# Kernel tuning notes

Hardware: AMD Instinct MI355X
Metric: run time of the kernel (lower is better)

The kernel has to match this reference:

```python
"""Hybrid diffusion / flow-matching backbone layer over latent tokens with a context prefix.

Inputs:
  x      (BATCH, SEQ, D_MODEL)      noisy latent tokens, flattened grid (row = t // GRID_W, col = t % GRID_W)
  c      (BATCH, D_MODEL)           conditioning vector (timestep + pooled condition)
  ctx    (BATCH, CTX_LEN, D_MODEL)  context tokens (un-noised prefix of the same trunk)
  c_ctx  (D_MODEL,)                 learned constant modulation vector for context tokens
  + per-layer parameters (leading DEPTH axis).
Output:
  (BATCH, SEQ, D_MODEL) latent stream after DEPTH layers and a final RMSNorm.

Each layer: adaLN-modulated RMSNorm -> ONE combined input projection whose columns are split into
two parallel head groups (chunked gMLP spatial gating | 2-D neighbourhood attention with relative
position bias; latent queries also see all context keys in the same softmax) -> concatenation ->
ONE output projection -> gated residual; then adaLN-modulated RMSNorm -> gated MLP with a centred
depthwise convolution over positions -> gated residual.
"""
import jax, jax.numpy as jnp
from jax import lax

D_MODEL = 4096
BATCH = 1
SEQ = 8192
DEPTH = 1

GRID_W = 64
CTX_LEN = 256
CHUNK = 128
HEAD_DIM = 128
MIX_WIDTH = D_MODEL
A_WIDTH = MIX_WIDTH // 2
A_GROUPS = A_WIDTH // HEAD_DIM
NA_WIDTH = MIX_WIDTH - A_WIDTH
NA_HEADS = NA_WIDTH // HEAD_DIM
NA_KH = 8
NA_KW = 16
IN_COLS = 2 * A_WIDTH + 3 * NA_WIDTH
KV_START = 2 * A_WIDTH + NA_WIDTH
D_FF = 256 * ((8 * D_MODEL // 3 + 255) // 256)
CONV_W = 3
EPS = 1e-6


def rmsnorm(x, g):
    x32 = x.astype(jnp.float32)
    y = x32 * lax.rsqrt(jnp.mean(x32 * x32, axis=-1, keepdims=True) + EPS)
    return (y * g.astype(jnp.float32)).astype(x.dtype)


def layernorm(x, g, b):
    x32 = x.astype(jnp.float32)
    mu = jnp.mean(x32, axis=-1, keepdims=True)
    var = jnp.mean(jnp.square(x32 - mu), axis=-1, keepdims=True)
    y = (x32 - mu) * lax.rsqrt(var + EPS)
    return (y * g.astype(jnp.float32) + b.astype(jnp.float32)).astype(x.dtype)


def adaln_params(cvec, w, b):
    m = jax.nn.silu(cvec) @ w + b
    return jnp.split(m[:, None, :], 6, axis=-1)


def modulate(h, shift, scale):
    return h * (1 + scale) + shift


def chunk_gmlp(u, v, ln_g, ln_b, w_s, b_s):
    """gMLP spatial gating inside 128-position chunks (bidirectional, unmasked W_s).
    u, v: (B, N, A_WIDTH) with N a multiple of CHUNK; w_s (G, CHUNK, CHUNK); b_s (G, CHUNK)."""
    B, N, _ = u.shape
    u = jax.nn.gelu(u)
    v = layernorm(jax.nn.gelu(v), ln_g, ln_b)
    v = v.reshape(B, N // CHUNK, CHUNK, A_GROUPS, HEAD_DIM)
    s = jnp.einsum('gpq,bnqgd->bnpgd', w_s, v) + b_s.T[None, None, :, :, None]
    return u * s.reshape(B, N, A_WIDTH)


def neighbourhood_attention(q, k, v, k_ctx, v_ctx, rpb):
    """2-D neighbourhood attention over the latent grid; each query attends in one softmax to its
    clamped min(8,ROWS) x 16 grid window (with per-head relative position bias) plus all context keys.
    q, k, v: (B, N, H, Dh); k_ctx, v_ctx: (B, C, H, Dh); rpb: (H, 2*NA_KH-1, 2*NA_KW-1)."""
    B, N, H, Dh = q.shape
    rows = N // GRID_W
    kh = min(NA_KH, rows)
    scale = Dh ** -0.5
    r = jnp.arange(rows)
    r0 = jnp.clip(r - kh // 2, 0, rows - kh)
    band = r0[:, None] + jnp.arange(kh)
    qg = q.reshape(B, rows, GRID_W, H, Dh)
    kg = k.reshape(B, rows, GRID_W, H, Dh)[:, band]
    vg = v.reshape(B, rows, GRID_W, H, Dh)[:, band]
    col = jnp.arange(GRID_W)
    c0 = jnp.clip(col - NA_KW // 2, 0, GRID_W - NA_KW)
    col_in = (col[None, :] >= c0[:, None]) & (col[None, :] < c0[:, None] + NA_KW)
    dr_idx = band - r[:, None] + (NA_KH - 1)
    dc_idx = jnp.clip(col[None, :] - col[:, None], -(NA_KW - 1), NA_KW - 1) + (NA_KW - 1)
    bias = rpb[:, dr_idx[:, None, :, None], dc_idx[None, :, None, :]]
    s_loc = jnp.einsum('brqhd,brikhd->bhrqik', qg, kg).astype(jnp.float32) * scale
    s_loc = s_loc + bias[None].astype(jnp.float32)
    s_loc = jnp.where(col_in[:, None, :], s_loc, -jnp.inf)
    s_ctx = jnp.einsum('brqhd,bchd->bhrqc', qg, k_ctx).astype(jnp.float32) * scale
    n_loc = kh * GRID_W
    s = jnp.concatenate([s_loc.reshape(B, H, rows, GRID_W, n_loc), s_ctx], axis=-1)
    p = jax.nn.softmax(s, axis=-1).astype(v.dtype)
    p_loc = p[..., :n_loc].reshape(B, H, rows, GRID_W, kh, GRID_W)
    p_ctx = p[..., n_loc:]
    out = jnp.einsum('bhrqik,brikhd->brqhd', p_loc, vg) + jnp.einsum('bhrqc,bchd->brqhd', p_ctx, v_ctx)
    return out.reshape(B, N, H * Dh)


def context_attention(q, k, v):
    s = jnp.einsum('bqhd,bkhd->bhqk', q, k).astype(jnp.float32) * (q.shape[-1] ** -0.5)
    p = jax.nn.softmax(s, axis=-1).astype(v.dtype)
    B, C = q.shape[0], q.shape[1]
    return jnp.einsum('bhqk,bkhd->bqhd', p, v).reshape(B, C, -1)


def conv_ffn(h, w_up, conv_w, conv_b, w_down):
    """Gated MLP with a centred width-3 depthwise convolution over positions on the gate branch.
    h: (B, N, D); w_up (D, 2*D_FF); conv_w (CONV_W, D_FF); conv_b (D_FF,); w_down (D_FF, D)."""
    N = h.shape[1]
    a, g = jnp.split(h @ w_up, 2, axis=-1)
    pad = CONV_W // 2
    ap = jnp.pad(a, ((0, 0), (pad, pad), (0, 0)))
    a = conv_b + sum(ap[:, t:t + N] * conv_w[t] for t in range(CONV_W))
    return (jax.nn.silu(a) * g) @ w_down


def setup_inputs(seed: int = 0) -> dict:
    key = jax.random.key(seed)
    ks = jax.random.split(key, 22)
    f32 = jnp.float32

    def nrm(k, shape, s):
        return jax.random.normal(k, shape, f32) * s

    return {
        "x": nrm(ks[0], (BATCH, SEQ, D_MODEL), 1.0),
        "c": nrm(ks[1], (BATCH, D_MODEL), 1.0),
        "ctx": nrm(ks[2], (BATCH, CTX_LEN, D_MODEL), 1.0),
        "c_ctx": nrm(ks[3], (D_MODEL,), 1.0),
        "w_ada": nrm(ks[4], (DEPTH, D_MODEL, 6 * D_MODEL), D_MODEL ** -0.5),
        "b_ada": nrm(ks[5], (DEPTH, 6 * D_MODEL), 0.02),
        "g_norm1": 1.0 + nrm(ks[6], (DEPTH, D_MODEL), 0.02),
        "w_in": nrm(ks[7], (DEPTH, D_MODEL, IN_COLS), D_MODEL ** -0.5),
        "a_ln_g": 1.0 + nrm(ks[8], (DEPTH, A_WIDTH), 0.02),
        "a_ln_b": nrm(ks[9], (DEPTH, A_WIDTH), 0.02),
        "a_w_s": nrm(ks[10], (DEPTH, A_GROUPS, CHUNK, CHUNK), CHUNK ** -0.5),
        "a_b_s": 1.0 + nrm(ks[11], (DEPTH, A_GROUPS, CHUNK), 0.02),
        "na_rpb": nrm(ks[12], (DEPTH, NA_HEADS, 2 * NA_KH - 1, 2 * NA_KW - 1), 0.1),
        "w_out": nrm(ks[13], (DEPTH, MIX_WIDTH, D_MODEL), MIX_WIDTH ** -0.5),
        "g_norm2": 1.0 + nrm(ks[14], (DEPTH, D_MODEL), 0.02),
        "w_up": nrm(ks[15], (DEPTH, D_MODEL, 2 * D_FF), D_MODEL ** -0.5),
        "conv_w": nrm(ks[16], (DEPTH, CONV_W, D_FF), CONV_W ** -0.5),
        "conv_b": nrm(ks[17], (DEPTH, D_FF), 0.02),
        "w_down": nrm(ks[18], (DEPTH, D_FF, D_MODEL), D_FF ** -0.5),
        "g_final": 1.0 + nrm(ks[19], (D_MODEL,), 0.02),
    }


def reference(x, c, ctx, c_ctx, w_ada, b_ada, g_norm1, w_in, a_ln_g, a_ln_b, a_w_s, a_b_s,
              na_rpb, w_out, g_norm2, w_up, conv_w, conv_b, w_down, g_final):
    B, N, _ = x.shape
    for l in range(DEPTH):
        sh1, sc1, gt1, sh2, sc2, gt2 = adaln_params(c, w_ada[l], b_ada[l])
        csh1, csc1, cgt1, csh2, csc2, cgt2 = adaln_params(c_ctx[None], w_ada[l], b_ada[l])

        h = modulate(rmsnorm(x, g_norm1[l]), sh1, sc1)
        hc = modulate(rmsnorm(ctx, g_norm1[l]), csh1, csc1)
        u, v, q, k, va = jnp.split(h @ w_in[l], [A_WIDTH, 2 * A_WIDTH, 2 * A_WIDTH + NA_WIDTH,
                                                KV_START + NA_WIDTH], axis=-1)
        kc, vc = jnp.split(hc @ w_in[l][:, KV_START:], 2, axis=-1)
        C = ctx.shape[1]
        kc = kc.reshape(B, C, NA_HEADS, HEAD_DIM)
        vc = vc.reshape(B, C, NA_HEADS, HEAD_DIM)
        y_a = chunk_gmlp(u, v, a_ln_g[l], a_ln_b[l], a_w_s[l], a_b_s[l])
        y_b = neighbourhood_attention(q.reshape(B, N, NA_HEADS, HEAD_DIM),
                                      k.reshape(B, N, NA_HEADS, HEAD_DIM),
                                      va.reshape(B, N, NA_HEADS, HEAD_DIM), kc, vc, na_rpb[l])
        x_new = x + gt1 * (jnp.concatenate([y_a, y_b], axis=-1) @ w_out[l])

        h2 = modulate(rmsnorm(x_new, g_norm2[l]), sh2, sc2)
        x_new = x_new + gt2 * conv_ffn(h2, w_up[l], conv_w[l], conv_b[l], w_down[l])

        if l + 1 < DEPTH:
            uc, vgc, qc = jnp.split(hc @ w_in[l][:, :KV_START], [A_WIDTH, 2 * A_WIDTH], axis=-1)
            yc_a = chunk_gmlp(uc, vgc, a_ln_g[l], a_ln_b[l], a_w_s[l], a_b_s[l])
            yc_b = context_attention(qc.reshape(B, C, NA_HEADS, HEAD_DIM), kc, vc)
            ctx = ctx + cgt1 * (jnp.concatenate([yc_a, yc_b], axis=-1) @ w_out[l])
            hc2 = modulate(rmsnorm(ctx, g_norm2[l]), csh2, csc2)
            ctx = ctx + cgt2 * conv_ffn(hc2, w_up[l], conv_w[l], conv_b[l], w_down[l])
        x = x_new
    return rmsnorm(x, g_final)
```

## Files before the change

kernel.hip:

```cpp
#include <hip/hip_runtime.h>
#include <cstdio>
#include <cstdint>

#ifndef MK_N_LAUNCHES
#define MK_N_LAUNCHES 1
#endif

namespace pg8 {
#define PG8_LAS __attribute__((address_space(3)))
typedef unsigned short bf16_t;
typedef short bf16x8 __attribute__((ext_vector_type(8)));
typedef float f32x4 __attribute__((ext_vector_type(4)));
typedef unsigned u32x4 __attribute__((ext_vector_type(4)));
constexpr int BM = 256, BK = 64, HALF = 128, HTB = HALF * BK * 2  , STAGE_BYTES = 8 * HTB, NXCD = 8, WGM = 8;

__host__ __device__ __forceinline__ int lds_byte(int r, int c) { const int st = (r >> 4) * 2 + (c >> 5), rr = r & 15, cc = c & 31, ob = rr * 64 + cc * 2; return st * 1024 + (ob ^ (((ob >> 9) & 1) << 5)); }
__host__ __device__ __forceinline__ void stage_rc(int b, int& R, int& C) { const int st = b / 1024, sb = b % 1024, swz = sb ^ (((sb >> 9) & 1) << 5); R = (st >> 1) * 16 + swz / 64; C = (st & 1) * 32 + (swz % 64) / 2; }
__host__ __device__ __forceinline__ int perm32(int rho) { const int n = rho >> 4, i = rho & 15; return 8 * (i >> 2) + 4 * n + (i & 3); }

struct Unit { int pm, pn; };
struct Gemm { const bf16_t* A; const bf16_t* Bt; int M, N, K; };

struct StaticOrder {
    int nM, nN, nwg, G, c;
    __host__ __device__ void init(int M, int N, int G_, int c_) { nM = M / BM; nN = N / BM; nwg = nM * nN; G = G_; c = c_; }
    __host__ __device__ bool next(int i, Unit& u) const {
        const long L = (long)i * G + c; if (L >= nwg) return false;
        int wgid = (int)L; { const int q = nwg / NXCD, r = nwg % NXCD, xcd = wgid % NXCD, off = wgid / NXCD; wgid = (xcd < r ? xcd * (q + 1) : r * (q + 1) + (xcd - r) * q) + off; }
        const int nig = WGM * nN, gid = wgid / nig, fm = gid * WGM, gsz = (nM - fm) < WGM ? (nM - fm) : WGM;
        u.pm = fm + ((wgid % nig) % gsz); u.pn = (wgid % nig) / gsz; return true;
    }
    __device__ __forceinline__ void a_ready(const Unit&) const {}
    __device__ __forceinline__ void done(const Unit&) const {}
};

typedef float f32x2_t __attribute__((ext_vector_type(2))); typedef __bf16 bf16x2_t __attribute__((ext_vector_type(2)));
__device__ __forceinline__ unsigned cvtpk(float lo, float hi) { f32x2_t v = {lo, hi}; bf16x2_t b = __builtin_convertvector(v, bf16x2_t); return __builtin_bit_cast(unsigned, b); }
__device__ __forceinline__ float gelu_t(float x) { const float u = x * (1.0f + 0.044715f * x * x); const float e = __builtin_amdgcn_exp2f(-2.302208198f * u); return x * __builtin_amdgcn_rcpf(1.0f + e); }
__device__ __forceinline__ float silu_f(float x) { const float e = __builtin_amdgcn_exp2f(-1.4426950409f * x); return x * __builtin_amdgcn_rcpf(1.0f + e); }

struct EpiIn {
    static constexpr bool PERM = true, AFTER_DRAIN = false;
    bf16_t* base; size_t seg_stride; float* vst;
    __device__ __forceinline__ void operator()(const f32x4 (&acc)[2][2][4][2], const Unit& u, int wr, int wc, int fr, int fq) const {
        const int seg = u.pn >> 3, colt = (u.pn & 7) * BM;
        bf16_t* O = base + (size_t)seg * seg_stride;
        const int row0 = u.pm * BM + wr * 64 + fr, col0 = colt + wc * 32 + 8 * fq;
#pragma unroll
        for (int ai = 0; ai < 2; ++ai)
#pragma unroll
            for (int m = 0; m < 4; ++m) { const int row = row0 + ai * HALF + m * 16; bf16_t* rowp = O + (size_t)row * 2048 + col0; float s = 0.f, s2 = 0.f;
#pragma unroll
                for (int bj = 0; bj < 2; ++bj) { f32x4 v0 = acc[ai][bj][m][0], v1 = acc[ai][bj][m][1];
                    if (seg < 2) {
#pragma unroll
                        for (int j = 0; j < 4; ++j) { v0[j] = gelu_t(v0[j]); v1[j] = gelu_t(v1[j]); }
                    }
                    if (seg == 1) {
#pragma unroll
                        for (int j = 0; j < 4; ++j) { s += v0[j] + v1[j]; s2 += v0[j] * v0[j] + v1[j] * v1[j]; }
                    }
                    u32x4 w; w.x = cvtpk(v0[0], v0[1]); w.y = cvtpk(v0[2], v0[3]); w.z = cvtpk(v1[0], v1[1]); w.w = cvtpk(v1[2], v1[3]);
                    *(u32x4*)(rowp + bj * HALF) = w; }
                if (seg == 1) { s += __shfl_xor(s, 16); s += __shfl_xor(s, 32); s2 += __shfl_xor(s2, 16); s2 += __shfl_xor(s2, 32);
                    if (fq == 0) { f32x2_t pr = {s, s2}; *(f32x2_t*)(vst + ((size_t)row * 32 + (u.pn - 8) * 4 + wc) * 2) = pr; } }
            }
    }
};
struct EpiRes {
    static constexpr bool PERM = false, AFTER_DRAIN = false;
    const float* base; float* out; const float* gate;
    __device__ __forceinline__ void operator()(const f32x4 (&acc)[2][2][4][2], const Unit& u, int wr, int wc, int fr, int fq) const {
        const int row0 = u.pm * BM + wr * 64 + fr, col0 = u.pn * BM + wc * 32 + 4 * fq;
        f32x4 gv[2][2];
#pragma unroll
        for (int bj = 0; bj < 2; ++bj)
#pragma unroll
            for (int n = 0; n < 2; ++n) gv[bj][n] = *(const f32x4*)(gate + col0 + bj * HALF + n * 16);
#pragma unroll
        for (int ai = 0; ai < 2; ++ai) {
            f32x4 bs[4][2][2];
#pragma unroll
            for (int m = 0; m < 4; ++m) { const size_t off = (size_t)(row0 + ai * HALF + m * 16) * 4096 + col0;
#pragma unroll
                for (int bj = 0; bj < 2; ++bj)
#pragma unroll
                    for (int n = 0; n < 2; ++n) bs[m][bj][n] = *(const f32x4*)(base + off + bj * HALF + n * 16); }
#pragma unroll
            for (int m = 0; m < 4; ++m) { const size_t off = (size_t)(row0 + ai * HALF + m * 16) * 4096 + col0;
#pragma unroll
                for (int bj = 0; bj < 2; ++bj)
#pragma unroll
                    for (int n = 0; n < 2; ++n) *(f32x4*)(out + off + bj * HALF + n * 16) = bs[m][bj][n] + gv[bj][n] * acc[ai][bj][m][n]; }
            asm volatile("" ::: "memory"); }
    }
};
template <int CTRL> __device__ __forceinline__ float dppf(float x) { return __builtin_bit_cast(float, __builtin_amdgcn_update_dpp(0, __builtin_bit_cast(int, x), CTRL, 0xf, 0xf, false)); }
struct EpiUpConv {
    static constexpr bool PERM = true, AFTER_DRAIN = false;
    bf16_t* ACT; float* HALO; const float* cw; const float* cb; int ld; int nrows;
    __device__ __forceinline__ void operator()(const f32x4 (&acc)[2][2][4][2], const Unit& u, int wr, int wc, int fr, int fq) const {
        const int ch0 = u.pn * HALF + wc * 32 + 8 * fq;
        float w0[8], w1[8], w2[8], bb[8];
#pragma unroll
        for (int h4 = 0; h4 < 2; ++h4) { const f32x4 a = *(const f32x4*)(cw + ch0 + 4 * h4), b = *(const f32x4*)(cw + ld + ch0 + 4 * h4), c = *(const f32x4*)(cw + 2 * ld + ch0 + 4 * h4), d = *(const f32x4*)(cb + ch0 + 4 * h4);
#pragma unroll
            for (int j = 0; j < 4; ++j) { w0[4 * h4 + j] = a[j]; w1[4 * h4 + j] = b[j]; w2[4 * h4 + j] = c[j]; bb[4 * h4 + j] = d[j]; } }
#pragma unroll
        for (int ai = 0; ai < 2; ++ai) { const int Rb = u.pm * BM + ai * HALF + wr * 64;
#pragma unroll
            for (int m = 0; m < 4; ++m) { float t[8], y[8];
#pragma unroll
                for (int c = 0; c < 8; ++c) { const int n = c >> 2, j = c & 3;
                    const float a = acc[ai][0][m][n][j];
                    const float am = m > 0 ? acc[ai][0][m > 0 ? m - 1 : 0][n][j] : 0.f, ap = m < 3 ? acc[ai][0][m < 3 ? m + 1 : 3][n][j] : 0.f;
                    const float prev = dppf<0x121>(fr == 15 ? am : a);
                    const float next = dppf<0x12F>(fr == 0 ? ap : a);
                    t[c] = bb[c] + w0[c] * prev + w1[c] * a + w2[c] * next;
                    y[c] = silu_f(t[c]) * acc[ai][1][m][n][j]; }
                const int row = Rb + 16 * m + fr;
                u32x4 w; w.x = cvtpk(y[0], y[1]); w.y = cvtpk(y[2], y[3]); w.z = cvtpk(y[4], y[5]); w.w = cvtpk(y[6], y[7]);
                *(u32x4*)(ACT + (size_t)row * ld + ch0) = w;
                if (m == 0 || m == 3) { const bool up = (m == 3);
                    const int R = up ? Rb + 64 : Rb;
                    if (fr == (up ? 15 : 0) && R != 0 && R != nrows) { float* hp = HALO + ((size_t)((R >> 6) * 2 + (up ? 0 : 1)) * 3) * ld + ch0;
#pragma unroll
                        for (int h4 = 0; h4 < 2; ++h4) { const f32x4 pv = {t[4 * h4], t[4 * h4 + 1], t[4 * h4 + 2], t[4 * h4 + 3]};
                            *(f32x4*)(hp + 4 * h4) = pv; *(f32x4*)(hp + ld + 4 * h4) = acc[ai][1][m][h4]; *(f32x4*)(hp + 2 * ld + 4 * h4) = acc[ai][0][m][h4]; } } }
            } }
    }
};

template <class Epi, class Sched, bool ALIGN_EPI = false, bool SP2 = false>
__device__ __forceinline__ void gemm_phase(PG8_LAS unsigned char* lds, const Gemm g, const Sched& S, const Epi& E) {
    const int tid = threadIdx.x, wid = __builtin_amdgcn_readfirstlane(tid >> 6), lane = tid & 63, wr = wid >> 2, wc = wid & 3, fr = lane & 15, fq = lane >> 4;
    const int K = g.K, nt = K / BK;
    unsigned voffA[2], voffB[2];
#pragma unroll
    for (int i = 0; i < 2; ++i) { int R, C; stage_rc(tid * 16 + i * 8192, R, C); const int Rb = Epi::PERM ? ((R & ~31) + perm32(R & 31)) : R;
        voffA[i] = (unsigned)(R * K + C) * 2u; voffB[i] = (unsigned)(Rb * K + C) * 2u; }
    const size_t kstep = (size_t)(BK * 2);
    const size_t hstep = (size_t)HALF * K * 2;
    const size_t tstep = 2 * hstep;
    const unsigned ldsw = (unsigned)wid * 1024u;
    const int aoff = lds_byte(wr * 64 + fr, fq * 8), boff = lds_byte(wc * 32 + fr, fq * 8);
#define PG8_SA(b, h) (((b) * 2 + (h)) * HTB)
#define PG8_SB(b, h) ((4 + (b) * 2 + (h)) * HTB)
#define PG8_STAGE(bufoff, gbase, voff) do { _Pragma("unroll") for (int _i = 0; _i < 2; ++_i) \
        __builtin_amdgcn_global_load_lds((const unsigned*)((const char*)(gbase) + (voff)[_i]), (PG8_LAS unsigned*)(lds + (bufoff) + ldsw + _i * 8192), 16, 0, 0); } while (0)
#define PG8_LDA(dst, b, h) do { _Pragma("unroll") for (int m = 0; m < 4; ++m) _Pragma("unroll") for (int k = 0; k < 2; ++k) dst[m][k] = *(const PG8_LAS bf16x8*)(lds + PG8_SA(b, h) + aoff + m * 2048 + k * 1024); } while (0)
#define PG8_LDB(dst, b, h) do { _Pragma("unroll") for (int n = 0; n < 2; ++n) _Pragma("unroll") for (int k = 0; k < 2; ++k) dst[n][k] = *(const PG8_LAS bf16x8*)(lds + PG8_SB(b, h) + boff + n * 2048 + k * 1024); } while (0)
#define PG8_MMA(ai, bj, At, Bt) do { __builtin_amdgcn_s_setprio(1); _Pragma("unroll") for (int m = 0; m < 4; ++m) _Pragma("unroll") for (int n = 0; n < 2; ++n) _Pragma("unroll") for (int k = 0; k < 2; ++k) \
        acc[ai][bj][m][n] = __builtin_amdgcn_mfma_f32_16x16x32_bf16(Bt[n][k], At[m][k], acc[ai][bj][m][n], 0, 0, 0); __builtin_amdgcn_s_setprio(0); } while (0)
#define PG8_WAIT_V(n) asm volatile("s_waitcnt vmcnt(" #n ")" ::: "memory")
#define PG8_WAIT_L(n) asm volatile("s_waitcnt lgkmcnt(" #n ")" ::: "memory")
#define PG8_BAR __builtin_amdgcn_s_barrier()
#define PG8_SCHED __builtin_amdgcn_sched_barrier(0)
    Unit cur, nxt; int ui = 0;
    if (!S.next(0, cur)) return;
    f32x4 acc[2][2][4][2];
#pragma unroll
    for (int a = 0; a < 2; ++a)
#pragma unroll
        for (int b = 0; b < 2; ++b)
#pragma unroll
            for (int m = 0; m < 4; ++m)
#pragma unroll
                for (int n = 0; n < 2; ++n) acc[a][b][m][n] = (f32x4){0.f, 0.f, 0.f, 0.f};
    bf16x8 At[4][2], B0[2][2], B1[2][2];
    const char* cA = (const char*)g.A + (size_t)cur.pm * tstep; const char* cB = (const char*)g.Bt + (size_t)cur.pn * tstep;
    S.a_ready(cur);
    if constexpr (SP2) {
        PG8_STAGE(PG8_SB(0, 0), cB, voffB); PG8_STAGE(PG8_SB(0, 1), cB + hstep, voffB); PG8_STAGE(PG8_SA(0, 0), cA, voffA); PG8_STAGE(PG8_SA(0, 1), cA + hstep, voffA);
        if (wr == 1) PG8_BAR;
        PG8_WAIT_V(2); PG8_BAR;
        PG8_STAGE(PG8_SB(1, 0), cB + kstep, voffB); PG8_STAGE(PG8_SA(1, 0), cA + kstep, voffA); PG8_STAGE(PG8_SB(1, 1), cB + hstep + kstep, voffB);
        PG8_WAIT_V(6); PG8_BAR;
    } else {
        PG8_STAGE(PG8_SB(0, 0), cB, voffB); PG8_STAGE(PG8_SA(0, 0), cA, voffA); PG8_STAGE(PG8_SB(0, 1), cB + hstep, voffB); PG8_STAGE(PG8_SA(0, 1), cA + hstep, voffA);
        if (wr == 1) PG8_BAR;
        PG8_WAIT_V(4); PG8_BAR;
        PG8_STAGE(PG8_SB(1, 0), cB + kstep, voffB); PG8_STAGE(PG8_SA(1, 0), cA + kstep, voffA); PG8_STAGE(PG8_SB(1, 1), cB + hstep + kstep, voffB);
        PG8_WAIT_V(6); PG8_BAR;
    }
    for (;;) {
        const bool has_next = S.next(ui + 1, nxt);
        const char* nA = has_next ? (const char*)g.A + (size_t)nxt.pm * tstep : cA; const char* nB = has_next ? (const char*)g.Bt + (size_t)nxt.pn * tstep : cB;
        for (int t = 0; t < nt; t += 2) {
            const bool last = (t == nt - 2);
            const char* a1 = cA + (size_t)(t + 1) * kstep;
            const char* a2 = last ? nA : cA + (size_t)(t + 2) * kstep; const char* b2 = last ? nB : cB + (size_t)(t + 2) * kstep;
            const char* a3 = a2 + kstep; const char* b3 = b2 + kstep;
            if (last && has_next) S.a_ready(nxt);
            if constexpr (SP2) {
            PG8_LDB(B0, 0, 0); PG8_LDB(B1, 0, 1); PG8_SCHED; PG8_LDA(At, 0, 0); PG8_STAGE(PG8_SA(1, 1), a1 + hstep, voffA);
            PG8_WAIT_V(8); PG8_WAIT_L(0); PG8_BAR; PG8_MMA(0, 0, At, B0); PG8_MMA(0, 1, At, B1); PG8_BAR; PG8_SCHED;
            PG8_LDA(At, 0, 1); PG8_STAGE(PG8_SB(0, 0), b2, voffB); PG8_STAGE(PG8_SB(0, 1), b2 + hstep, voffB); PG8_STAGE(PG8_SA(0, 0), a2, voffA);
            PG8_WAIT_V(8); PG8_WAIT_L(0); PG8_BAR; PG8_MMA(1, 0, At, B0); PG8_MMA(1, 1, At, B1); PG8_BAR; PG8_SCHED;
            PG8_LDB(B0, 1, 0); PG8_LDB(B1, 1, 1); PG8_SCHED; PG8_LDA(At, 1, 0); PG8_STAGE(PG8_SA(0, 1), a2 + hstep, voffA);
            PG8_WAIT_V(8); PG8_WAIT_L(0); PG8_BAR; PG8_MMA(0, 0, At, B0); PG8_MMA(0, 1, At, B1); PG8_BAR; PG8_SCHED;
            PG8_LDA(At, 1, 1); PG8_STAGE(PG8_SB(1, 0), b3, voffB); PG8_STAGE(PG8_SB(1, 1), b3 + hstep, voffB); PG8_STAGE(PG8_SA(1, 0), a3, voffA);
            PG8_WAIT_V(8); PG8_WAIT_L(0); PG8_BAR; PG8_MMA(1, 0, At, B0); PG8_MMA(1, 1, At, B1); PG8_BAR; PG8_SCHED;
            } else {
            PG8_LDB(B0, 0, 0); PG8_SCHED; PG8_LDA(At, 0, 0); PG8_STAGE(PG8_SA(1, 1), a1 + hstep, voffA);
            PG8_WAIT_L(8); PG8_BAR; PG8_WAIT_L(0); PG8_MMA(0, 0, At, B0); PG8_BAR; PG8_SCHED;
            PG8_LDB(B1, 0, 1); PG8_STAGE(PG8_SB(0, 0), b2, voffB);
            PG8_BAR; PG8_WAIT_L(0); PG8_MMA(0, 1, At, B1); PG8_BAR;
            PG8_LDA(At, 0, 1); PG8_STAGE(PG8_SA(0, 0), a2, voffA);
            PG8_BAR; PG8_WAIT_L(0); PG8_MMA(1, 0, At, B0); PG8_BAR; PG8_SCHED;
            PG8_STAGE(PG8_SB(0, 1), b2 + hstep, voffB);
            PG8_WAIT_V(6); PG8_BAR; PG8_MMA(1, 1, At, B1); PG8_BAR;
            PG8_LDB(B0, 1, 0); PG8_SCHED; PG8_LDA(At, 1, 0); PG8_STAGE(PG8_SA(0, 1), a2 + hstep, voffA);
            PG8_WAIT_L(8); PG8_BAR; PG8_WAIT_L(0); PG8_MMA(0, 0, At, B0); PG8_BAR; PG8_SCHED;
            PG8_LDB(B1, 1, 1); PG8_STAGE(PG8_SB(1, 0), b3, voffB);
            PG8_BAR; PG8_WAIT_L(0); PG8_MMA(0, 1, At, B1); PG8_BAR;
            PG8_LDA(At, 1, 1); PG8_STAGE(PG8_SA(1, 0), a3, voffA);
            PG8_BAR; PG8_WAIT_L(0); PG8_MMA(1, 0, At, B0); PG8_BAR; PG8_SCHED;
            PG8_STAGE(PG8_SB(1, 1), b3 + hstep, voffB);
            PG8_WAIT_V(6); PG8_BAR; PG8_MMA(1, 1, At, B1); PG8_BAR;
            }
        }
        if constexpr (ALIGN_EPI) { if (wr == 0) PG8_BAR; }
        if constexpr (!Epi::AFTER_DRAIN) { E(acc, cur, wr, wc, fr, fq); S.done(cur); }
        if (!has_next) break;
#pragma unroll
        for (int a = 0; a < 2; ++a)
#pragma unroll
            for (int b = 0; b < 2; ++b)
#pragma unroll
                for (int m = 0; m < 4; ++m)
#pragma unroll
                    for (int n = 0; n < 2; ++n) acc[a][b][m][n] = (f32x4){0.f, 0.f, 0.f, 0.f};
        cur = nxt; cA = nA; cB = nB; ++ui;
        if constexpr (ALIGN_EPI) { if (wr == 1) PG8_BAR; }
    }
    PG8_WAIT_V(0);
    if constexpr (!ALIGN_EPI) { if (wr == 0) PG8_BAR; }
    PG8_BAR;
    if constexpr (Epi::AFTER_DRAIN) { E.fused(acc, cur, wr, wc, fr, fq, lds, wid, lane); S.done(cur); }
#undef PG8_SA
#undef PG8_SB
#undef PG8_STAGE
#undef PG8_LDA
#undef PG8_LDB
#undef PG8_MMA
#undef PG8_WAIT_V
#undef PG8_WAIT_L
#undef PG8_BAR
#undef PG8_SCHED
}
}

constexpr int NWAVES = 8;
constexpr int N_LAUNCHES = MK_N_LAUNCHES;
constexpr int N_PHASES = 11;
constexpr int DM = 4096, SEQ = 8192, CTXL = 256, GW = 64, GROWS = 128, HD = 128;
constexpr int AW = 2048, NAW = 2048, NHEADS = 16, KH = 8, KW = 16;
constexpr int INC = 10240, KVS = 6144, DFF = 11008, ADA = 6 * DM;
constexpr int MROWS = SEQ + CTXL;
constexpr float EPS = 1e-6f;
constexpr int GEMV_KS = 64;
constexpr size_t MiB = 1u << 20;
constexpr size_t WS_CTL = 0, CTL_ZERO_BYTES = 1 * MiB;
constexpr size_t WS_WIN = 2 * MiB;
constexpr size_t WS_WOUT = 82 * MiB;
constexpr size_t WS_WUP = 114 * MiB;
constexpr size_t WS_WDN = 286 * MiB;
constexpr size_t WS_H = 372 * MiB;
constexpr size_t WS_U = 438 * MiB, SEG_BYTES = 32 * MiB;
constexpr size_t WS_KC = 598 * MiB, WS_VC = 599 * MiB;
constexpr size_t WS_Y = 600 * MiB;
constexpr size_t WS_AB = 664 * MiB, WS_GB = 836 * MiB;
constexpr size_t WS_ACT = 1008 * MiB;
constexpr size_t WS_PART = 1180 * MiB;
constexpr size_t WS_ADA = 1192 * MiB;
constexpr size_t WS_VST = 1193 * MiB;
constexpr size_t WS_END = 1196 * MiB;
constexpr int CW_BAR = 4096;
constexpr int RING_OFF = 0, RING_BYTES = 131072;
constexpr int LDSCTL_OFF = RING_BYTES, MISC_OFF = LDSCTL_OFF + 320;
constexpr int LDS_BYTES = 147456;
static_assert(MISC_OFF + 128 <= LDS_BYTES, "LDS map");

#define GAS __attribute__((address_space(1)))
#define LAS __attribute__((address_space(3)))
typedef unsigned short bf16;
typedef unsigned v4u __attribute__((ext_vector_type(4)));
typedef unsigned v2u __attribute__((ext_vector_type(2)));
typedef float f32x4 __attribute__((ext_vector_type(4)));
typedef float f32x2 __attribute__((ext_vector_type(2)));
typedef short bf16x8 __attribute__((ext_vector_type(8)));
typedef short s16x4 __attribute__((ext_vector_type(4)));
typedef short v4i16_t __attribute__((ext_vector_type(4)));
typedef GAS unsigned gu32;
#define RLX_AGENT __ATOMIC_RELAXED, __HIP_MEMORY_SCOPE_AGENT
#define LDS_WAIT() asm volatile("s_waitcnt lgkmcnt(0)" ::: "memory")
#define VM_WAIT() asm volatile("s_waitcnt vmcnt(0)" ::: "memory")
using pg8::cvtpk; using pg8::gelu_t; using pg8::silu_f;
__device__ __forceinline__ float bf_lo(unsigned w) { return __uint_as_float(w << 16); }
__device__ __forceinline__ float bf_hi(unsigned w) { return __uint_as_float(w & 0xffff0000u); }
__device__ __forceinline__ s16x4 vtr(const LAS unsigned char* p) { return __builtin_bit_cast(s16x4, __builtin_amdgcn_ds_read_tr16_b64_v4i16((LAS v4i16_t*)p)); }
__device__ __forceinline__ float wave_sum(float v) {
#pragma unroll
    for (int o = 1; o < 64; o <<= 1) v += __shfl_xor(v, o);
    return v;
}
#define XB_TMO      128
#define XB_XCNT(j)  (256  + 64 * (j))
#define XB_XSUB(j)  (1280 + 64 * (j))
#define XB_XGEN(j)  (2304 + 64 * (j))
#define XB_TOP      3328
#define XB_TOPGEN   3392
#define XCD_BAR_WORDS 3456
#define XB_SPIN_CAP (1u << 18)

__device__ __forceinline__ unsigned xb_ld(unsigned* p)              { return __hip_atomic_load(p, __ATOMIC_RELAXED, __HIP_MEMORY_SCOPE_AGENT); }
__device__ __forceinline__ unsigned xb_add(unsigned* p, unsigned v) { return __hip_atomic_fetch_add(p, v, __ATOMIC_RELAXED, __HIP_MEMORY_SCOPE_AGENT); }
__device__ __forceinline__ unsigned xb_xcc_id() { return (unsigned)__builtin_amdgcn_s_getreg((3 << 11) | 20) & 0xFu; }
#define XB_SPIN(cond, bar) do { unsigned _sp = 0; while (cond) { __builtin_amdgcn_s_sleep(1); \
    if ((++_sp & 255u) == 0u) { if (xb_ld(&(bar)[XB_TMO])) break; if (_sp > XB_SPIN_CAP) { atomicAdd(&(bar)[XB_TMO], 1u); break; } } } } while (0)

struct XcdBarrier {
    unsigned* bar; unsigned x;
    volatile LAS unsigned* st;
};

__device__ __forceinline__ XcdBarrier xcd_barrier_post(unsigned* bar, volatile LAS unsigned* st) {
    XcdBarrier b; b.bar = bar; b.x = xb_xcc_id(); b.st = st;
    if (threadIdx.x == 0) (void)xb_add(&bar[XB_XCNT(b.x)], 1u);
    return b;
}
__device__ __forceinline__ void xcd_barrier_complete(unsigned* bar, unsigned x, unsigned& nloc, unsigned& nx) {
    const unsigned G = gridDim.x * gridDim.y * gridDim.z;
    unsigned sum, cnt, mine, sp = 0u;
    for (;;) {
        sum = 0u; cnt = 0u; mine = 0u;
#pragma unroll
        for (unsigned j = 0; j < 16; ++j) { const unsigned c = xb_ld(&bar[XB_XCNT(j)]); sum += c; cnt += (c > 0u) ? 1u : 0u; mine = (j == x) ? c : mine; }
        if (sum == G) break;
        __builtin_amdgcn_s_sleep(1);
        if ((++sp & 255u) == 0u) { if (xb_ld(&bar[XB_TMO])) break; if (sp > XB_SPIN_CAP) { atomicAdd(&bar[XB_TMO], 1u); break; } }
    }
    nloc = mine > 0u ? mine : 1u; nx = cnt > 0u ? cnt : 1u;
}

__device__ __forceinline__ void xcd_barrier(const XcdBarrier& b) {
    asm volatile("s_waitcnt vmcnt(0)" ::: "memory");
    __syncthreads();
    if (threadIdx.x == 0) {
        unsigned* bar = b.bar;
        __builtin_amdgcn_s_waitcnt(0);
        unsigned nloc = b.st[0], nx = b.st[1];
        if (nloc == 0u) { xcd_barrier_complete(bar, b.x, nloc, nx); b.st[0] = nloc; b.st[1] = nx; }
        const unsigned old = xb_add(&bar[XB_XSUB(b.x)], 1u);
        const unsigned gen = old / nloc;
        if (old + 1u == (gen + 1u) * nloc) {
            __builtin_amdgcn_fence(__ATOMIC_RELEASE, "agent");
            asm volatile("s_waitcnt vmcnt(0)" ::: "memory");
            const unsigned og = xb_add(&bar[XB_TOP], 1u);
            const unsigned tg = og / nx;
            if (og + 1u == (tg + 1u) * nx) xb_add(&bar[XB_TOPGEN], 1u);
            else XB_SPIN(xb_ld(&bar[XB_TOPGEN]) == tg, bar);
            __builtin_amdgcn_fence(__ATOMIC_ACQUIRE, "agent");
            xb_add(&bar[XB_XGEN(b.x)], 1u);
            asm volatile("s_waitcnt vmcnt(0)" ::: "memory");
        } else {
            XB_SPIN(xb_ld(&bar[XB_XGEN(b.x)]) == gen, bar);
            __builtin_amdgcn_fence(__ATOMIC_ACQUIRE, "agent");
            asm volatile("s_waitcnt vmcnt(0)" ::: "memory");
        }
    }
    __syncthreads();
}

struct Frame {
    LAS unsigned char* lds;
    volatile LAS unsigned* MISC;
    gu32* ctl;
    int tid, lane, wave;
    int vcu, G;
    const float *x, *cvec, *ctx, *cctx, *w_ada, *b_ada, *g1, *w_in, *ln_g, *ln_b, *w_s, *b_s, *rpb, *w_out, *g2, *w_up, *conv_w, *conv_b, *w_down, *g_final;
    float* out;
    bf16 *WIN, *WOUT, *WUP, *WDN, *H, *U, *V, *Q, *K, *VA, *KC, *VC, *Y, *AB, *GB, *ACT;
    float *PART, *ADAV, *VST, *HALO;
};

__device__ __forceinline__ void tr_item(const float* W, int K, int N, bf16* WT, int k0, int n0, int drow0, LAS float* scr, int lane) {
#pragma unroll 8
    for (int i = 0; i < 32; ++i) { const int kk = 2 * i + (lane >> 5); scr[kk * 33 + (lane & 31)] = W[(size_t)(k0 + kk) * N + n0 + (lane & 31)]; }
    LDS_WAIT(); asm volatile("" ::: "memory");
    const int c = lane & 7;
#pragma unroll
    for (int j = 0; j < 4; ++j) { const int n = (lane >> 3) + 8 * j; const LAS float* s = scr + (8 * c) * 33 + n;
        v4u o; o.x = cvtpk(s[0 * 33], s[1 * 33]); o.y = cvtpk(s[2 * 33], s[3 * 33]); o.z = cvtpk(s[4 * 33], s[5 * 33]); o.w = cvtpk(s[6 * 33], s[7 * 33]);
        *(GAS v4u*)(WT + (size_t)(drow0 + n) * K + k0 + 8 * c) = o; }
    LDS_WAIT(); asm volatile("" ::: "memory");
}
__device__ __forceinline__ void gemv_item(Frame& F, int item) {
    const int cc = item % 96, ks = item / 96, k0 = ks * 64;
    const float s0v = silu_f(F.cvec[k0 + F.lane]), s1v = silu_f(F.cctx[k0 + F.lane]);
    const GAS float* W = (const GAS float*)F.w_ada + (size_t)k0 * ADA + cc * 256 + 4 * F.lane;
    f32x4 a0 = {0.f, 0.f, 0.f, 0.f}, a1 = {0.f, 0.f, 0.f, 0.f};
#pragma unroll 8
    for (int kk = 0; kk < 64; ++kk) {
        const f32x4 w = *(const GAS f32x4*)(W + (size_t)kk * ADA);
        const float s0 = __uint_as_float(__builtin_amdgcn_readlane(__float_as_uint(s0v), kk));
        const float s1 = __uint_as_float(__builtin_amdgcn_readlane(__float_as_uint(s1v), kk));
        a0 += w * s0; a1 += w * s1;
    }
    GAS float* P = (GAS float*)F.PART + ((size_t)ks * 2) * ADA + cc * 256 + 4 * F.lane;
    *(GAS f32x4*)P = a0; *(GAS f32x4*)(P + ADA) = a1;
}
__device__ __forceinline__ void p0_phase(Frame& F) {
    LAS float* scr = (LAS float*)(F.lds + RING_OFF + F.wave * 16384);
    const int gw = F.vcu * NWAVES + F.wave, NGW = F.G * NWAVES;
    for (int it = gw; it < 96 * GEMV_KS; it += NGW) gemv_item(F, it);
    constexpr int NB_IN = INC / 32, I_IN = (DM / 64) * NB_IN;
    for (int it = gw; it < I_IN; it += NGW) { const int kb = it / NB_IN, nb = it % NB_IN; tr_item(F.w_in, DM, INC, F.WIN, 64 * kb, 32 * nb, 32 * nb, scr, F.lane); }
}
__device__ __forceinline__ void p1_phase(Frame& F) {
    LAS float* scr = (LAS float*)(F.lds + RING_OFF + F.wave * 16384);
    const int gw = F.vcu * NWAVES + F.wave, NGW = F.G * NWAVES;
    for (int i = F.vcu * 512 + F.tid; i < 2 * ADA; i += F.G * 512) { const int v = i / ADA, n = i - v * ADA; float s = F.b_ada[n];
#pragma unroll 8
        for (int ks = 0; ks < GEMV_KS; ++ks) s += F.PART[((size_t)ks * 2 + v) * ADA + n];
        F.ADAV[i] = s; }
    constexpr int NB_O = DM / 32, I_O = (DM / 64) * NB_O;
    constexpr int NB_U = (2 * DFF) / 32, I_U = (DM / 64) * NB_U;
    constexpr int NB_D = DM / 32, I_D = (DFF / 64) * NB_D;
    for (int it = gw; it < I_O + I_U + I_D; it += NGW) {
        int r = it;
        if (r < I_O) { const int kb = r / NB_O, nb = r % NB_O; tr_item(F.w_out, DM, DM, F.WOUT, 64 * kb, 32 * nb, 32 * nb, scr, F.lane); continue; } r -= I_O;
        if (r < I_U) { const int kb = r / NB_U, nb = r % NB_U; const int n0 = 32 * nb; const int isg = n0 >= DFF ? 1 : 0; const int f = n0 - isg * DFF;
                       tr_item(F.w_up, DM, 2 * DFF, F.WUP, 64 * kb, n0, 256 * (f >> 7) + 128 * isg + (f & 127), scr, F.lane); continue; } r -= I_U;
        { const int kb = r / NB_D, nb = r % NB_D; tr_item(F.w_down, DFF, DM, F.WDN, 64 * kb, 32 * nb, 32 * nb, scr, F.lane); }
    }
}
template <bool F32OUT>
__device__ __forceinline__ void norm_rows(Frame& F, const float* src, void* dst, int nrows, const LAS float* TA, const LAS float* TB) {
    const int gw = F.vcu * NWAVES + F.wave, NGW = F.G * NWAVES;
    for (int row = gw; row < nrows; row += NGW) {
        const GAS f32x4* xr = (const GAS f32x4*)(src + (size_t)row * DM) + F.lane;
        f32x4 v[16]; float ss = 0.f;
#pragma unroll
        for (int j = 0; j < 16; ++j) { v[j] = xr[64 * j]; ss += (v[j].x * v[j].x + v[j].y * v[j].y) + (v[j].z * v[j].z + v[j].w * v[j].w); }
        ss = wave_sum(ss);
        const float rstd = 1.0f / sqrtf(ss * (1.0f / DM) + EPS);
        if (F32OUT) { GAS f32x4* o = (GAS f32x4*)((float*)dst + (size_t)row * DM) + F.lane;
#pragma unroll
            for (int j = 0; j < 16; ++j) { const f32x4 a = *(const LAS f32x4*)(TA + 4 * (F.lane + 64 * j)); o[64 * j] = v[j] * rstd * a; } }
        else { GAS v2u* o = (GAS v2u*)((bf16*)dst + (size_t)row * DM) + F.lane;
#pragma unroll
            for (int j = 0; j < 16; ++j) { const f32x4 a = *(const LAS f32x4*)(TA + 4 * (F.lane + 64 * j)), b = *(const LAS f32x4*)(TB + 4 * (F.lane + 64 * j));
                const f32x4 y = v[j] * rstd * a + b; v2u w; w.x = cvtpk(y.x, y.y); w.y = cvtpk(y.z, y.w); o[64 * j] = w; } }
    }
}
__device__ __forceinline__ void build_tables(Frame& F, const float* g, const float* scale, const float* shift, LAS float* TA, LAS float* TB) {
    for (int i = F.tid; i < DM; i += NWAVES * 64) { TA[i] = scale ? g[i] * (1.0f + scale[i]) : g[i]; TB[i] = shift ? shift[i] : 0.f; }
    LDS_WAIT(); __syncthreads();
}
__device__ __forceinline__ void ctx_kv(Frame& F) {
    for (int b = F.vcu; b < 256; b += F.G) {
        const int tm = b >> 6, tn = b & 63, wm = F.wave >> 2, wn = F.wave & 3, g = F.lane >> 4, qi = F.lane & 15;
        const GAS bf16* Ap = (const GAS bf16*)F.H + (size_t)(SEQ + 64 * tm + 32 * wm + qi) * DM + 8 * g;
        const GAS bf16* Bp = (const GAS bf16*)F.WIN + (size_t)(KVS + 64 * tn + 16 * wn + qi) * DM + 8 * g;
        f32x4 acc0 = {0.f, 0.f, 0.f, 0.f}, acc1 = {0.f, 0.f, 0.f, 0.f};
#pragma unroll 4
        for (int k = 0; k < DM; k += 32) {
            const bf16x8 a0 = *(const GAS bf16x8*)(Ap + k), a1 = *(const GAS bf16x8*)(Ap + (size_t)16 * DM + k), bb = *(const GAS bf16x8*)(Bp + k);
            acc0 = __builtin_amdgcn_mfma_f32_16x16x32_bf16(a0, bb, acc0, 0, 0, 0);
            acc1 = __builtin_amdgcn_mfma_f32_16x16x32_bf16(a1, bb, acc1, 0, 0, 0);
        }
        const int col = 64 * tn + 16 * wn + qi;
        GAS bf16* dst = (GAS bf16*)(col < NAW ? F.KC : F.VC) + (col & (NAW - 1));
        const int rbase = 64 * tm + 32 * wm + 4 * g;
#pragma unroll
        for (int j = 0; j < 4; ++j) { dst[(size_t)(rbase + j) * NAW] = (bf16)(cvtpk(acc0[j], 0.f) & 0xffffu); dst[(size_t)(rbase + 16 + j) * NAW] = (bf16)(cvtpk(acc1[j], 0.f) & 0xffffu); }
    }
}
constexpr int GM_STAT = 0, GM_WS = 1024, GM_WS_STRIDE = 272, GM_VLN = GM_WS + 128 * GM_WS_STRIDE, GM_VLN_STRIDE = 288, GM_END = GM_VLN + 128 * GM_VLN_STRIDE;
static_assert(GM_END <= RING_BYTES, "gMLP LDS");
__device__ __forceinline__ void gmlp_unit(Frame& F, int c, int gch) {
    LAS unsigned char* L = F.lds + RING_OFF;
    LAS f32x2* STAT = (LAS f32x2*)(L + GM_STAT);
    const int tid = F.tid, lane = F.lane, g = lane >> 4, qi = lane & 15;
    if (tid < 128) { const GAS f32x2* p = (const GAS f32x2*)F.VST + (size_t)(128 * c + tid) * 32; float s = 0.f, s2 = 0.f;
#pragma unroll 8
        for (int i = 0; i < 32; ++i) { const f32x2 t = p[i]; s += t.x; s2 += t.y; }
        const float mean = s * (1.0f / AW), var = s2 * (1.0f / AW) - mean * mean; f32x2 st = {mean, 1.0f / sqrtf(var + EPS)}; STAT[tid] = st; }
#pragma unroll
    for (int i = 0; i < 8; ++i) { const int idx = tid + 512 * i, p = idx >> 5, q4 = idx & 31;
        const f32x4 w = *(const GAS f32x4*)(F.w_s + ((size_t)gch * 128 + p) * 128 + 4 * q4);
        v2u o; o.x = cvtpk(w.x, w.y); o.y = cvtpk(w.z, w.w); *(LAS v2u*)(L + GM_WS + p * GM_WS_STRIDE + 8 * q4) = o; }
    LDS_WAIT(); __syncthreads();
    { const int ch8 = tid & 15; const int cb = gch * 128 + 8 * ch8;
      const f32x4 lg0 = *(const GAS f32x4*)(F.ln_g + cb), lg1 = *(const GAS f32x4*)(F.ln_g + cb + 4), lb0 = *(const GAS f32x4*)(F.ln_b + cb), lb1 = *(const GAS f32x4*)(F.ln_b + cb + 4);
#pragma unroll
      for (int i = 0; i < 4; ++i) { const int q = (tid >> 4) + 32 * i;
          const v4u raw = *(const GAS v4u*)(F.V + (size_t)(128 * c + q) * AW + cb);
          const f32x2 st = STAT[q]; const float mu = st.x, rs = st.y;
          v4u o;
          o.x = cvtpk((bf_lo(raw.x) - mu) * rs * lg0.x + lb0.x, (bf_hi(raw.x) - mu) * rs * lg0.y + lb0.y);
          o.y = cvtpk((bf_lo(raw.y) - mu) * rs * lg0.z + lb0.z, (bf_hi(raw.y) - mu) * rs * lg0.w + lb0.w);
          o.z = cvtpk((bf_lo(raw.z) - mu) * rs * lg1.x + lb1.x, (bf_hi(raw.z) - mu) * rs * lg1.y + lb1.y);
          o.w = cvtpk((bf_lo(raw.w) - mu) * rs * lg1.z + lb1.z, (bf_hi(raw.w) - mu) * rs * lg1.w + lb1.w);
          *(LAS v4u*)(L + GM_VLN + q * GM_VLN_STRIDE + 16 * ch8) = o; } }
    LDS_WAIT(); __syncthreads();
    f32x4 acc[8];
#pragma unroll
    for (int nf = 0; nf < 8; ++nf) acc[nf] = (f32x4){0.f, 0.f, 0.f, 0.f};
    const LAS unsigned char* va = L + GM_VLN + (4 * g + (qi >> 2)) * GM_VLN_STRIDE + 32 * F.wave + 8 * (qi & 3);
    const LAS unsigned char* wa = L + GM_WS + qi * GM_WS_STRIDE + 8 * g;
#pragma unroll
    for (int kb = 0; kb < 4; ++kb) {
        const s16x4 lo = vtr(va + kb * 32 * GM_VLN_STRIDE), hi = vtr(va + (kb * 32 + 16) * GM_VLN_STRIDE);
        const bf16x8 af = (bf16x8){lo[0], lo[1], lo[2], lo[3], hi[0], hi[1], hi[2], hi[3]};
#pragma unroll
        for (int nf = 0; nf < 8; ++nf) {
            const s16x4 b0 = *(const LAS s16x4*)(wa + nf * 16 * GM_WS_STRIDE + kb * 64), b1 = *(const LAS s16x4*)(wa + nf * 16 * GM_WS_STRIDE + kb * 64 + 32);
            const bf16x8 bfr = (bf16x8){b0[0], b0[1], b0[2], b0[3], b1[0], b1[1], b1[2], b1[3]};
            acc[nf] = __builtin_amdgcn_mfma_f32_16x16x32_bf16(af, bfr, acc[nf], 0, 0, 0);
        }
    }
#pragma unroll
    for (int nf = 0; nf < 8; ++nf) { const int p = 16 * nf + qi; const size_t row = (size_t)(128 * c + p); const int col = 128 * gch + 16 * F.wave + 4 * g;
        const float bs = F.b_s[gch * 128 + p];
        const v2u gu = *(const GAS v2u*)(F.U + row * AW + col);
        v2u o; o.x = cvtpk(bf_lo(gu.x) * (acc[nf][0] + bs), bf_hi(gu.x) * (acc[nf][1] + bs)); o.y = cvtpk(bf_lo(gu.y) * (acc[nf][2] + bs), bf_hi(gu.y) * (acc[nf][3] + bs));
        *(GAS v2u*)(F.Y + row * DM + col) = o; }
    LDS_WAIT(); __syncthreads();
}
constexpr int NAK_STRIDE = 272, NAV_STRIDE = 288, NA_KBUF = 64 * NAK_STRIDE, NA_VBUF = 64 * NAV_STRIDE, NA_BUF = NA_KBUF + NA_VBUF;
static_assert(2 * NA_BUF <= RING_BYTES, "NA LDS");
__device__ __forceinline__ void na_wg_unit(Frame& F, int h, int rp) {
    LAS unsigned char* L = F.lds + RING_OFF;
    const int tid = F.tid, lane = F.lane, g = lane >> 4, qi = lane & 15;
    const int ri = F.wave >> 2, jb = F.wave & 3, r = 2 * rp + ri;
    const int r0 = min(max(r - KH / 2, 0), GROWS - KH);
    const int kr_lo = min(max(2 * rp - KH / 2, 0), GROWS - KH), kr_hi = min(max(2 * rp + 1 - KH / 2, 0), GROWS - KH) + KH - 1;
    const int nsteps = 4 + (kr_hi - kr_lo + 1);
    const int qc = 16 * jb + qi, tq = GW * r + qc;
    const int c0 = min(max(qc - KW / 2, 0), GW - KW);
    const float SCALE = 0.08838834764831845f, L2E = 1.4426950408889634f;
    const GAS bf16* Qp = (const GAS bf16*)F.Q + (size_t)tq * NAW + h * HD + 8 * g;
    bf16x8 qf[4];
#pragma unroll
    for (int s = 0; s < 4; ++s) qf[s] = *(const GAS bf16x8*)(Qp + 32 * s);
    f32x4 o[8];
#pragma unroll
    for (int nf = 0; nf < 8; ++nf) o[nf] = (f32x4){0.f, 0.f, 0.f, 0.f};
    float m = -1e30f, l = 0.f;
    const int lrow = tid >> 4, lch = tid & 15;
    const size_t lofs = (size_t)lrow * NAW + h * HD + 8 * lch;
    const int kw_off = lrow * NAK_STRIDE + 16 * lch, vw_off = NA_KBUF + lrow * NAV_STRIDE + 16 * lch;
    v4u kreg[2], vreg[2];
    { const GAS bf16* Kb = (const GAS bf16*)F.KC + lofs; const GAS bf16* Vb = (const GAS bf16*)F.VC + lofs;
#pragma unroll
      for (int i = 0; i < 2; ++i) { kreg[i] = *(const GAS v4u*)(Kb + (size_t)32 * i * NAW); vreg[i] = *(const GAS v4u*)(Vb + (size_t)32 * i * NAW); }
#pragma unroll
      for (int i = 0; i < 2; ++i) { *(LAS v4u*)(L + kw_off + 32 * i * NAK_STRIDE) = kreg[i]; *(LAS v4u*)(L + vw_off + 32 * i * NAV_STRIDE) = vreg[i]; }
      LDS_WAIT(); __syncthreads(); }
    const int ka_off = qi * NAK_STRIDE + 16 * g;
    const int tr_off = NA_KBUF + (4 * g + (qi >> 2)) * NAV_STRIDE + 8 * (qi & 3);
#pragma unroll 1
    for (int st = 0; st < nsteps; ++st) {
        const bool more = st + 1 < nsteps;
        if (more) { const int s1 = st + 1; const GAS bf16 *Kb, *Vb;
            if (s1 < 4) { Kb = (const GAS bf16*)F.KC + (size_t)(64 * s1) * NAW + lofs; Vb = (const GAS bf16*)F.VC + (size_t)(64 * s1) * NAW + lofs; }
            else { const size_t tok0 = (size_t)GW * (kr_lo + s1 - 4); Kb = (const GAS bf16*)F.K + tok0 * NAW + lofs; Vb = (const GAS bf16*)F.VA + tok0 * NAW + lofs; }
#pragma unroll
            for (int i = 0; i < 2; ++i) { kreg[i] = *(const GAS v4u*)(Kb + (size_t)32 * i * NAW); vreg[i] = *(const GAS v4u*)(Vb + (size_t)32 * i * NAW); } }
        const LAS unsigned char* B = L + (st & 1) * NA_BUF;
        const bool local = st >= 4; const int kr = kr_lo + st - 4;
        const bool active = !local || (kr >= r0 && kr < r0 + KH);
        if (active) {
            const int dr = kr - r + (KH - 1);
#pragma unroll
            for (int half = 0; half < 2; ++half) {
                if (local && ((jb == 0 && half == 1) || (jb == 3 && half == 0))) continue;
                const LAS unsigned char* Kt = B + ka_off + 32 * half * NAK_STRIDE;
                f32x4 s0 = {0.f, 0.f, 0.f, 0.f}, s1 = {0.f, 0.f, 0.f, 0.f};
#pragma unroll
                for (int s = 0; s < 4; ++s) {
                    const bf16x8 k0 = *(const LAS bf16x8*)(Kt + 64 * s), k1 = *(const LAS bf16x8*)(Kt + 16 * NAK_STRIDE + 64 * s);
                    s0 = __builtin_amdgcn_mfma_f32_16x16x32_bf16(k0, qf[s], s0, 0, 0, 0);
                    s1 = __builtin_amdgcn_mfma_f32_16x16x32_bf16(k1, qf[s], s1, 0, 0, 0);
                }
                float xs[8];
#pragma unroll
                for (int e = 0; e < 4; ++e) { xs[e] = s0[e] * SCALE; xs[4 + e] = s1[e] * SCALE; }
                if (local) {
#pragma unroll
                    for (int e = 0; e < 8; ++e) { const int kc = 32 * half + 16 * (e >> 2) + 4 * g + (e & 3); const bool valid = (kc >= c0) && (kc < c0 + KW);
                        const int dc = min(max(kc - qc + (KW - 1), 0), 2 * KW - 2);
                        const float bias = F.rpb[(h * (2 * KH - 1) + dr) * (2 * KW - 1) + dc];
                        xs[e] = valid ? xs[e] + bias : -INFINITY; }
                }
                float mx = fmaxf(fmaxf(fmaxf(xs[0], xs[1]), fmaxf(xs[2], xs[3])), fmaxf(fmaxf(xs[4], xs[5]), fmaxf(xs[6], xs[7])));
                mx = fmaxf(mx, __shfl_xor(mx, 16)); mx = fmaxf(mx, __shfl_xor(mx, 32));
                const float mn = fmaxf(m, mx), alpha = __builtin_amdgcn_exp2f((m - mn) * L2E);
                float ps = 0.f; float p[8];
#pragma unroll
                for (int e = 0; e < 8; ++e) { p[e] = __builtin_amdgcn_exp2f((xs[e] - mn) * L2E); ps += p[e]; }
                l = l * alpha + ps; m = mn;
#pragma unroll
                for (int nf = 0; nf < 8; ++nf) o[nf] = o[nf] * alpha;
                const v4u pw = {cvtpk(p[0], p[1]), cvtpk(p[2], p[3]), cvtpk(p[4], p[5]), cvtpk(p[6], p[7])};
                const bf16x8 pf = __builtin_bit_cast(bf16x8, pw);
                const LAS unsigned char* Vt = B + tr_off + 32 * half * NAV_STRIDE;
#pragma unroll
                for (int nf = 0; nf < 8; ++nf) {
                    const s16x4 lo = vtr(Vt + 32 * nf), hi = vtr(Vt + 16 * NAV_STRIDE + 32 * nf);
                    const bf16x8 vf = (bf16x8){lo[0], lo[1], lo[2], lo[3], hi[0], hi[1], hi[2], hi[3]};
                    o[nf] = __builtin_amdgcn_mfma_f32_16x16x32_bf16(vf, pf, o[nf], 0, 0, 0);
                }
            }
        }
        if (more) { LAS unsigned char* W = L + ((st + 1) & 1) * NA_BUF;
#pragma unroll
            for (int i = 0; i < 2; ++i) { *(LAS v4u*)(W + kw_off + 32 * i * NAK_STRIDE) = kreg[i]; *(LAS v4u*)(W + vw_off + 32 * i * NAV_STRIDE) = vreg[i]; } }
        LDS_WAIT(); __syncthreads();
    }
    l += __shfl_xor(l, 16); l += __shfl_xor(l, 32);
    const float inv = 1.0f / l;
    GAS bf16* Op = (GAS bf16*)F.Y + (size_t)tq * DM + AW + h * HD + 4 * g;
#pragma unroll
    for (int nf = 0; nf < 8; ++nf) { v2u w; w.x = cvtpk(o[nf][0] * inv, o[nf][1] * inv); w.y = cvtpk(o[nf][2] * inv, o[nf][3] * inv); *(GAS v2u*)(Op + 16 * nf) = w; }
}
__device__ __forceinline__ void conv_fix(Frame& F) {
    constexpr int NCG = DFF / 4, TOTAL = (SEQ / 64 - 1) * 2 * NCG;
    for (int it = F.vcu * 512 + F.tid; it < TOTAL; it += F.G * 512) {
        const int cg = it % NCG, rem = it / NCG, side = rem & 1, bd = 1 + (rem >> 1), f = 4 * cg;
        const GAS float* H0 = (const GAS float*)F.HALO + ((size_t)(bd * 2 + 0) * 3) * DFF + f; const GAS float* H1 = (const GAS float*)F.HALO + ((size_t)(bd * 2 + 1) * 3) * DFF + f;
        const GAS float* Hm = side ? H1 : H0; const GAS float* Ho = side ? H0 : H1;
        const f32x4 P = *(const GAS f32x4*)Hm, gg = *(const GAS f32x4*)(Hm + DFF), ao = *(const GAS f32x4*)(Ho + 2 * DFF);
        const f32x4 w = *(const GAS f32x4*)((const GAS float*)F.conv_w + (side ? 0 : 2 * DFF) + f);
        const f32x4 t = P + w * ao;
        const int row = 64 * bd - 1 + side;
        v2u o; o.x = cvtpk(silu_f(t.x) * gg.x, silu_f(t.y) * gg.y); o.y = cvtpk(silu_f(t.z) * gg.z, silu_f(t.w) * gg.w);
        *(GAS v2u*)((GAS bf16*)F.ACT + (size_t)row * DFF + f) = o;
    }
}

struct Args { const float* in[20]; float* out; unsigned char* ws; int ph_lo, ph_hi; };
__global__ void __launch_bounds__(NWAVES * 64, 2) mk_fwd(Args args) {
    extern __shared__ __attribute__((aligned(16))) unsigned char lds[];
    Frame F;
    F.lds = (LAS unsigned char*)lds;
    F.MISC = (volatile LAS unsigned*)(F.lds + MISC_OFF);
    F.tid = threadIdx.x; F.lane = F.tid & 63; F.wave = __builtin_amdgcn_readfirstlane(F.tid >> 6);
    F.G = gridDim.x; { const int bx = blockIdx.x; F.vcu = (F.G % 8 == 0) ? (bx % 8) * (F.G / 8) + bx / 8 : bx; }
    unsigned char* ws = args.ws;
    F.ctl = (gu32*)(ws + WS_CTL);
    F.x = args.in[0]; F.cvec = args.in[1]; F.ctx = args.in[2]; F.cctx = args.in[3]; F.w_ada = args.in[4]; F.b_ada = args.in[5]; F.g1 = args.in[6]; F.w_in = args.in[7];
    F.ln_g = args.in[8]; F.ln_b = args.in[9]; F.w_s = args.in[10]; F.b_s = args.in[11]; F.rpb = args.in[12]; F.w_out = args.in[13]; F.g2 = args.in[14]; F.w_up = args.in[15];
    F.conv_w = args.in[16]; F.conv_b = args.in[17]; F.w_down = args.in[18]; F.g_final = args.in[19]; F.out = args.out;
    F.WIN = (bf16*)(ws + WS_WIN); F.WOUT = (bf16*)(ws + WS_WOUT); F.WUP = (bf16*)(ws + WS_WUP); F.WDN = (bf16*)(ws + WS_WDN); F.H = (bf16*)(ws + WS_H);
    F.U = (bf16*)(ws + WS_U); F.V = (bf16*)(ws + WS_U + SEG_BYTES); F.Q = (bf16*)(ws + WS_U + 2 * SEG_BYTES); F.K = (bf16*)(ws + WS_U + 3 * SEG_BYTES); F.VA = (bf16*)(ws + WS_U + 4 * SEG_BYTES);
    F.KC = (bf16*)(ws + WS_KC); F.VC = (bf16*)(ws + WS_VC); F.Y = (bf16*)(ws + WS_Y); F.AB = (bf16*)(ws + WS_AB); F.GB = (bf16*)(ws + WS_GB); F.ACT = (bf16*)(ws + WS_ACT);
    F.PART = (float*)(ws + WS_PART); F.ADAV = (float*)(ws + WS_ADA); F.VST = (float*)(ws + WS_VST); F.HALO = (float*)(ws + WS_AB);
    for (int u = F.tid; u < (LDS_BYTES - LDSCTL_OFF) / 4; u += NWAVES * 64) ((LAS unsigned*)(F.lds + LDSCTL_OFF))[u] = 0u;
    __syncthreads();
    XcdBarrier bar; bar.bar = (unsigned*)(F.ctl + CW_BAR); bar.x = 0; bar.st = nullptr;
    if (N_LAUNCHES == 1) bar = xcd_barrier_post((unsigned*)(F.ctl + CW_BAR), F.MISC + 8);
#define GRID_BAR() do { if (N_LAUNCHES == 1) xcd_barrier(bar); } while (0)
    const int lo = args.ph_lo, hi = args.ph_hi;
#define IN(k) (lo <= (k) && (k) < hi)
#define BOTH(k) (IN(k) && IN((k) + 1))
    LAS float* TA = (LAS float*)(F.lds + RING_OFF); LAS float* TB = TA + DM;

    if (IN(0)) { p0_phase(F); if (BOTH(0)) GRID_BAR(); }
    if (IN(1)) { p1_phase(F); if (BOTH(1)) GRID_BAR(); }
    if (IN(2)) {
        build_tables(F, F.g1, F.ADAV + DM, F.ADAV, TA, TB);
        norm_rows<false>(F, F.x, F.H, SEQ, TA, TB);
        __syncthreads();
        build_tables(F, F.g1, F.ADAV + ADA + DM, F.ADAV + ADA, TA, TB);
        norm_rows<false>(F, F.ctx, F.H + (size_t)SEQ * DM, CTXL, TA, TB);
        __syncthreads();
        if (BOTH(2)) GRID_BAR();
    }
    if (IN(3)) {
        ctx_kv(F);
        VM_WAIT(); __syncthreads();
        pg8::Gemm g{F.H, F.WIN, SEQ, INC, DM}; pg8::StaticOrder S; S.init(SEQ, INC, F.G, (int)blockIdx.x);
        pg8::EpiIn E{F.U, (size_t)SEG_BYTES / 2, F.VST};
        pg8::gemm_phase<pg8::EpiIn, pg8::StaticOrder, true, true>(F.lds + RING_OFF, g, S, E);
        if (BOTH(3)) GRID_BAR();
    }
    if (IN(4)) {
        for (int uid = F.vcu; uid < 1024; uid += F.G) gmlp_unit(F, uid >> 4, uid & 15);
        __syncthreads();
        for (int uid = F.vcu; uid < NHEADS * (GROWS / 2); uid += F.G) na_wg_unit(F, uid >> 6, uid & 63);
        __syncthreads();
        if (BOTH(4)) GRID_BAR();
    }
    if (IN(5)) {
        pg8::Gemm g{F.Y, F.WOUT, SEQ, DM, DM}; pg8::StaticOrder S; S.init(SEQ, DM, F.G, (int)blockIdx.x);
        pg8::EpiRes E{F.x, F.out, F.ADAV + 2 * DM};
        pg8::gemm_phase<pg8::EpiRes, pg8::StaticOrder, true, true>(F.lds + RING_OFF, g, S, E);
        if (BOTH(5)) GRID_BAR();
    }
    if (IN(6)) {
        build_tables(F, F.g2, F.ADAV + 4 * DM, F.ADAV + 3 * DM, TA, TB);
        norm_rows<false>(F, F.out, F.H, SEQ, TA, TB);
        __syncthreads();
        if (BOTH(6)) GRID_BAR();
    }
    if (IN(7)) {
        pg8::Gemm g{F.H, F.WUP, SEQ, 2 * DFF, DM}; pg8::StaticOrder S; S.init(SEQ, 2 * DFF, F.G, (int)blockIdx.x);
        pg8::EpiUpConv E{F.ACT, F.HALO, F.conv_w, F.conv_b, DFF, SEQ};
        pg8::gemm_phase<pg8::EpiUpConv, pg8::StaticOrder, true, true>(F.lds + RING_OFF, g, S, E);
        if (BOTH(7)) GRID_BAR();
    }
    if (IN(8)) { conv_fix(F); if (BOTH(8)) GRID_BAR(); }
    if (IN(9)) {
        pg8::Gemm g{F.ACT, F.WDN, SEQ, DM, DFF}; pg8::StaticOrder S; S.init(SEQ, DM, F.G, (int)blockIdx.x);
        pg8::EpiRes E{F.out, F.out, F.ADAV + 5 * DM};
        pg8::gemm_phase<pg8::EpiRes, pg8::StaticOrder, true, true>(F.lds + RING_OFF, g, S, E);
        if (BOTH(9)) GRID_BAR();
    }
    if (IN(10)) {
        build_tables(F, F.g_final, nullptr, nullptr, TA, TB);
        norm_rows<true>(F, F.out, F.out, SEQ, TA, TB);
    }
#undef IN
#undef BOTH
}

extern "C" void kernel_launch(void* const* d_in, const int* in_sizes, int n_in, void* d_out, int out_size, void* d_ws, size_t ws_size, hipStream_t stream) {
    static int grid = 0;
    if (grid == 0) {
        if (n_in != 20 || in_sizes[0] != SEQ * DM || out_size != SEQ * DM || ws_size < WS_END) { fprintf(stderr, "kernel_launch: unexpected shapes (n_in %d, in0 %d, out %d, ws %zu); nothing launched\n", n_in, n_in > 0 ? in_sizes[0] : -1, out_size, ws_size); grid = -1; return; }
        int dev = 0, cus = 0, per_cu = 0;
        if (hipGetDevice(&dev) != hipSuccess || hipDeviceGetAttribute(&cus, hipDeviceAttributeMultiprocessorCount, dev) != hipSuccess) { fprintf(stderr, "kernel_launch: device query failed\n"); grid = -1; return; }
        if (hipFuncSetAttribute((const void*)mk_fwd, hipFuncAttributeMaxDynamicSharedMemorySize, LDS_BYTES) != hipSuccess) { fprintf(stderr, "kernel_launch: hipFuncSetAttribute failed\n"); grid = -1; return; }
        if (hipOccupancyMaxActiveBlocksPerMultiprocessor(&per_cu, (const void*)mk_fwd, NWAVES * 64, LDS_BYTES) != hipSuccess || per_cu < 1)
            fprintf(stderr, "kernel_launch: note: occupancy query reports %d workgroups per CU\n", per_cu);
        (void)hipGetLastError();
        grid = cus;
    }
    if (grid < 0) return;
    if (hipMemsetAsync((char*)d_ws + WS_CTL, 0, CTL_ZERO_BYTES, stream) != hipSuccess) { fprintf(stderr, "kernel_launch: memset failed\n"); return; }
    Args a{};
    for (int i = 0; i < 20; ++i) a.in[i] = (const float*)d_in[i];
    a.out = (float*)d_out; a.ws = (unsigned char*)d_ws;
    for (int li = 0; li < N_LAUNCHES; ++li) {
        a.ph_lo = (N_LAUNCHES == 1) ? 0 : li; a.ph_hi = (N_LAUNCHES == 1) ? N_PHASES : li + 1;
        hipLaunchKernelGGL(mk_fwd, dim3(grid), dim3(NWAVES * 64), LDS_BYTES, stream, a);
        const hipError_t le = hipPeekAtLastError();
        if (le != hipSuccess) { fprintf(stderr, "kernel_launch: launch %d failed: %s\n", li, hipGetErrorName(le)); break; }
    }
}
```

Before: 3.067 ms.

## Pad GEMM operand row strides and restructure neighbourhood attention softmax

Adds explicit leading dimensions to the GEMM descriptor and pads weight, activation and intermediate buffers by 64 elements per row. This is meant to avoid power-of-two strides that cause channel or bank conflicts in global loads. The workspace map is reorganised and shrunk, and the residual epilogue now interleaves loads and stores. The neighbourhood attention loop now processes both key halves per step with a single conditional rescale and skips inactive halves. These changes add stride arithmetic and a riskier softmax path.

Result: no change. 3.027 ms (-1.3%).

```diff
diff --git a/kernel.hip b/kernel.hip
--- a/kernel.hip
+++ b/kernel.hip
@@ -19,7 +19,7 @@
 __host__ __device__ __forceinline__ int perm32(int rho) { const int n = rho >> 4, i = rho & 15; return 8 * (i >> 2) + 4 * n + (i & 3); }
 
 struct Unit { int pm, pn; };
-struct Gemm { const bf16_t* A; const bf16_t* Bt; int M, N, K; };
+struct Gemm { const bf16_t* A; const bf16_t* Bt; int M, N, K, lda, ldb; };
 
 struct StaticOrder {
     int nM, nN, nwg, G, c;
@@ -78,27 +78,20 @@
 #pragma unroll
             for (int n = 0; n < 2; ++n) gv[bj][n] = *(const f32x4*)(gate + col0 + bj * HALF + n * 16);
 #pragma unroll
-        for (int ai = 0; ai < 2; ++ai) {
-            f32x4 bs[4][2][2];
+        for (int ai = 0; ai < 2; ++ai)
 #pragma unroll
             for (int m = 0; m < 4; ++m) { const size_t off = (size_t)(row0 + ai * HALF + m * 16) * 4096 + col0;
 #pragma unroll
                 for (int bj = 0; bj < 2; ++bj)
 #pragma unroll
-                    for (int n = 0; n < 2; ++n) bs[m][bj][n] = *(const f32x4*)(base + off + bj * HALF + n * 16); }
-#pragma unroll
-            for (int m = 0; m < 4; ++m) { const size_t off = (size_t)(row0 + ai * HALF + m * 16) * 4096 + col0;
-#pragma unroll
-                for (int bj = 0; bj < 2; ++bj)
-#pragma unroll
-                    for (int n = 0; n < 2; ++n) *(f32x4*)(out + off + bj * HALF + n * 16) = bs[m][bj][n] + gv[bj][n] * acc[ai][bj][m][n]; }
-            asm volatile("" ::: "memory"); }
+                    for (int n = 0; n < 2; ++n) { const f32x4 bs = *(const f32x4*)(base + off + bj * HALF + n * 16); *(f32x4*)(out + off + bj * HALF + n * 16) = bs + gv[bj][n] * acc[ai][bj][m][n]; }
+                asm volatile("" ::: "memory"); }
     }
 };
 template <int CTRL> __device__ __forceinline__ float dppf(float x) { return __builtin_bit_cast(float, __builtin_amdgcn_update_dpp(0, __builtin_bit_cast(int, x), CTRL, 0xf, 0xf, false)); }
 struct EpiUpConv {
     static constexpr bool PERM = true, AFTER_DRAIN = false;
-    bf16_t* ACT; float* HALO; const float* cw; const float* cb; int ld; int nrows;
+    bf16_t* ACT; float* HALO; const float* cw; const float* cb; int ld; int nrows; int ldact;
     __device__ __forceinline__ void operator()(const f32x4 (&acc)[2][2][4][2], const Unit& u, int wr, int wc, int fr, int fq) const {
         const int ch0 = u.pn * HALF + wc * 32 + 8 * fq;
         float w0[8], w1[8], w2[8], bb[8];
@@ -120,7 +113,7 @@
                     y[c] = silu_f(t[c]) * acc[ai][1][m][n][j]; }
                 const int row = Rb + 16 * m + fr;
                 u32x4 w; w.x = cvtpk(y[0], y[1]); w.y = cvtpk(y[2], y[3]); w.z = cvtpk(y[4], y[5]); w.w = cvtpk(y[6], y[7]);
-                *(u32x4*)(ACT + (size_t)row * ld + ch0) = w;
+                *(u32x4*)(ACT + (size_t)row * ldact + ch0) = w;
                 if (m == 0 || m == 3) { const bool up = (m == 3);
                     const int R = up ? Rb + 64 : Rb;
                     if (fr == (up ? 15 : 0) && R != 0 && R != nrows) { float* hp = HALO + ((size_t)((R >> 6) * 2 + (up ? 0 : 1)) * 3) * ld + ch0;
@@ -138,10 +131,10 @@
     unsigned voffA[2], voffB[2];
 #pragma unroll
     for (int i = 0; i < 2; ++i) { int R, C; stage_rc(tid * 16 + i * 8192, R, C); const int Rb = Epi::PERM ? ((R & ~31) + perm32(R & 31)) : R;
-        voffA[i] = (unsigned)(R * K + C) * 2u; voffB[i] = (unsigned)(Rb * K + C) * 2u; }
+        voffA[i] = (unsigned)(R * g.lda + C) * 2u; voffB[i] = (unsigned)(Rb * g.ldb + C) * 2u; }
     const size_t kstep = (size_t)(BK * 2);
-    const size_t hstep = (size_t)HALF * K * 2;
-    const size_t tstep = 2 * hstep;
+    const size_t hstepA = (size_t)HALF * g.lda * 2, hstepB = (size_t)HALF * g.ldb * 2;
+    const size_t tstepA = 2 * hstepA, tstepB = 2 * hstepB;
     const unsigned ldsw = (unsigned)wid * 1024u;
     const int aoff = lds_byte(wr * 64 + fr, fq * 8), boff = lds_byte(wc * 32 + fr, fq * 8);
 #define PG8_SA(b, h) (((b) * 2 + (h)) * HTB)
@@ -168,24 +161,24 @@
 #pragma unroll
                 for (int n = 0; n < 2; ++n) acc[a][b][m][n] = (f32x4){0.f, 0.f, 0.f, 0.f};
     bf16x8 At[4][2], B0[2][2], B1[2][2];
-    const char* cA = (const char*)g.A + (size_t)cur.pm * tstep; const char* cB = (const char*)g.Bt + (size_t)cur.pn * tstep;
+    const char* cA = (const char*)g.A + (size_t)cur.pm * tstepA; const char* cB = (const char*)g.Bt + (size_t)cur.pn * tstepB;
     S.a_ready(cur);
     if constexpr (SP2) {
-        PG8_STAGE(PG8_SB(0, 0), cB, voffB); PG8_STAGE(PG8_SB(0, 1), cB + hstep, voffB); PG8_STAGE(PG8_SA(0, 0), cA, voffA); PG8_STAGE(PG8_SA(0, 1), cA + hstep, voffA);
+        PG8_STAGE(PG8_SB(0, 0), cB, voffB); PG8_STAGE(PG8_SB(0, 1), cB + hstepB, voffB); PG8_STAGE(PG8_SA(0, 0), cA, voffA); PG8_STAGE(PG8_SA(0, 1), cA + hstepA, voffA);
         if (wr == 1) PG8_BAR;
         PG8_WAIT_V(2); PG8_BAR;
-        PG8_STAGE(PG8_SB(1, 0), cB + kstep, voffB); PG8_STAGE(PG8_SA(1, 0), cA + kstep, voffA); PG8_STAGE(PG8_SB(1, 1), cB + hstep + kstep, voffB);
+        PG8_STAGE(PG8_SB(1, 0), cB + kstep, voffB); PG8_STAGE(PG8_SA(1, 0), cA + kstep, voffA); PG8_STAGE(PG8_SB(1, 1), cB + hstepB + kstep, voffB);
         PG8_WAIT_V(6); PG8_BAR;
     } else {
-        PG8_STAGE(PG8_SB(0, 0), cB, voffB); PG8_STAGE(PG8_SA(0, 0), cA, voffA); PG8_STAGE(PG8_SB(0, 1), cB + hstep, voffB); PG8_STAGE(PG8_SA(0, 1), cA + hstep, voffA);
+        PG8_STAGE(PG8_SB(0, 0), cB, voffB); PG8_STAGE(PG8_SA(0, 0), cA, voffA); PG8_STAGE(PG8_SB(0, 1), cB + hstepB, voffB); PG8_STAGE(PG8_SA(0, 1), cA + hstepA, voffA);
         if (wr == 1) PG8_BAR;
         PG8_WAIT_V(4); PG8_BAR;
-        PG8_STAGE(PG8_SB(1, 0), cB + kstep, voffB); PG8_STAGE(PG8_SA(1, 0), cA + kstep, voffA); PG8_STAGE(PG8_SB(1, 1), cB + hstep + kstep, voffB);
+        PG8_STAGE(PG8_SB(1, 0), cB + kstep, voffB); PG8_STAGE(PG8_SA(1, 0), cA + kstep, voffA); PG8_STAGE(PG8_SB(1, 1), cB + hstepB + kstep, voffB);
         PG8_WAIT_V(6); PG8_BAR;
     }
     for (;;) {
         const bool has_next = S.next(ui + 1, nxt);
-        const char* nA = has_next ? (const char*)g.A + (size_t)nxt.pm * tstep : cA; const char* nB = has_next ? (const char*)g.Bt + (size_t)nxt.pn * tstep : cB;
+        const char* nA = has_next ? (const char*)g.A + (size_t)nxt.pm * tstepA : cA; const char* nB = has_next ? (const char*)g.Bt + (size_t)nxt.pn * tstepB : cB;
         for (int t = 0; t < nt; t += 2) {
             const bool last = (t == nt - 2);
             const char* a1 = cA + (size_t)(t + 1) * kstep;
@@ -193,30 +186,30 @@
             const char* a3 = a2 + kstep; const char* b3 = b2 + kstep;
             if (last && has_next) S.a_ready(nxt);
             if constexpr (SP2) {
-            PG8_LDB(B0, 0, 0); PG8_LDB(B1, 0, 1); PG8_SCHED; PG8_LDA(At, 0, 0); PG8_STAGE(PG8_SA(1, 1), a1 + hstep, voffA);
+            PG8_LDB(B0, 0, 0); PG8_LDB(B1, 0, 1); PG8_SCHED; PG8_LDA(At, 0, 0); PG8_STAGE(PG8_SA(1, 1), a1 + hstepA, voffA);
             PG8_WAIT_V(8); PG8_WAIT_L(0); PG8_BAR; PG8_MMA(0, 0, At, B0); PG8_MMA(0, 1, At, B1); PG8_BAR; PG8_SCHED;
-            PG8_LDA(At, 0, 1); PG8_STAGE(PG8_SB(0, 0), b2, voffB); PG8_STAGE(PG8_SB(0, 1), b2 + hstep, voffB); PG8_STAGE(PG8_SA(0, 0), a2, voffA);
+            PG8_LDA(At, 0, 1); PG8_STAGE(PG8_SB(0, 0), b2, voffB); PG8_STAGE(PG8_SB(0, 1), b2 + hstepB, voffB); PG8_STAGE(PG8_SA(0, 0), a2, voffA);
             PG8_WAIT_V(8); PG8_WAIT_L(0); PG8_BAR; PG8_MMA(1, 0, At, B0); PG8_MMA(1, 1, At, B1); PG8_BAR; PG8_SCHED;
-            PG8_LDB(B0, 1, 0); PG8_LDB(B1, 1, 1); PG8_SCHED; PG8_LDA(At, 1, 0); PG8_STAGE(PG8_SA(0, 1), a2 + hstep, voffA);
+            PG8_LDB(B0, 1, 0); PG8_LDB(B1, 1, 1); PG8_SCHED; PG8_LDA(At, 1, 0); PG8_STAGE(PG8_SA(0, 1), a2 + hstepA, voffA);
             PG8_WAIT_V(8); PG8_WAIT_L(0); PG8_BAR; PG8_MMA(0, 0, At, B0); PG8_MMA(0, 1, At, B1); PG8_BAR; PG8_SCHED;
-            PG8_LDA(At, 1, 1); PG8_STAGE(PG8_SB(1, 0), b3, voffB); PG8_STAGE(PG8_SB(1, 1), b3 + hstep, voffB); PG8_STAGE(PG8_SA(1, 0), a3, voffA);
+            PG8_LDA(At, 1, 1); PG8_STAGE(PG8_SB(1, 0), b3, voffB); PG8_STAGE(PG8_SB(1, 1), b3 + hstepB, voffB); PG8_STAGE(PG8_SA(1, 0), a3, voffA);
             PG8_WAIT_V(8); PG8_WAIT_L(0); PG8_BAR; PG8_MMA(1, 0, At, B0); PG8_MMA(1, 1, At, B1); PG8_BAR; PG8_SCHED;
             } else {
-            PG8_LDB(B0, 0, 0); PG8_SCHED; PG8_LDA(At, 0, 0); PG8_STAGE(PG8_SA(1, 1), a1 + hstep, voffA);
+            PG8_LDB(B0, 0, 0); PG8_SCHED; PG8_LDA(At, 0, 0); PG8_STAGE(PG8_SA(1, 1), a1 + hstepA, voffA);
             PG8_WAIT_L(8); PG8_BAR; PG8_WAIT_L(0); PG8_MMA(0, 0, At, B0); PG8_BAR; PG8_SCHED;
             PG8_LDB(B1, 0, 1); PG8_STAGE(PG8_SB(0, 0), b2, voffB);
             PG8_BAR; PG8_WAIT_L(0); PG8_MMA(0, 1, At, B1); PG8_BAR;
             PG8_LDA(At, 0, 1); PG8_STAGE(PG8_SA(0, 0), a2, voffA);
             PG8_BAR; PG8_WAIT_L(0); PG8_MMA(1, 0, At, B0); PG8_BAR; PG8_SCHED;
-            PG8_STAGE(PG8_SB(0, 1), b2 + hstep, voffB);
+            PG8_STAGE(PG8_SB(0, 1), b2 + hstepB, voffB);
             PG8_WAIT_V(6); PG8_BAR; PG8_MMA(1, 1, At, B1); PG8_BAR;
-            PG8_LDB(B0, 1, 0); PG8_SCHED; PG8_LDA(At, 1, 0); PG8_STAGE(PG8_SA(0, 1), a2 + hstep, voffA);
+            PG8_LDB(B0, 1, 0); PG8_SCHED; PG8_LDA(At, 1, 0); PG8_STAGE(PG8_SA(0, 1), a2 + hstepA, voffA);
             PG8_WAIT_L(8); PG8_BAR; PG8_WAIT_L(0); PG8_MMA(0, 0, At, B0); PG8_BAR; PG8_SCHED;
             PG8_LDB(B1, 1, 1); PG8_STAGE(PG8_SB(1, 0), b3, voffB);
             PG8_BAR; PG8_WAIT_L(0); PG8_MMA(0, 1, At, B1); PG8_BAR;
             PG8_LDA(At, 1, 1); PG8_STAGE(PG8_SA(1, 0), a3, voffA);
             PG8_BAR; PG8_WAIT_L(0); PG8_MMA(1, 0, At, B0); PG8_BAR; PG8_SCHED;
-            PG8_STAGE(PG8_SB(1, 1), b3 + hstep, voffB);
+            PG8_STAGE(PG8_SB(1, 1), b3 + hstepB, voffB);
             PG8_WAIT_V(6); PG8_BAR; PG8_MMA(1, 1, At, B1); PG8_BAR;
             }
         }
@@ -262,20 +255,23 @@
 constexpr int GEMV_KS = 64;
 constexpr size_t MiB = 1u << 20;
 constexpr size_t WS_CTL = 0, CTL_ZERO_BYTES = 1 * MiB;
+constexpr int LDW = DM + 64, LDH = DM + 64, LDACT = DFF + 64;
 constexpr size_t WS_WIN = 2 * MiB;
-constexpr size_t WS_WOUT = 82 * MiB;
-constexpr size_t WS_WUP = 114 * MiB;
-constexpr size_t WS_WDN = 286 * MiB;
-constexpr size_t WS_H = 372 * MiB;
-constexpr size_t WS_U = 438 * MiB, SEG_BYTES = 32 * MiB;
-constexpr size_t WS_KC = 598 * MiB, WS_VC = 599 * MiB;
-constexpr size_t WS_Y = 600 * MiB;
-constexpr size_t WS_AB = 664 * MiB, WS_GB = 836 * MiB;
-constexpr size_t WS_ACT = 1008 * MiB;
-constexpr size_t WS_PART = 1180 * MiB;
-constexpr size_t WS_ADA = 1192 * MiB;
-constexpr size_t WS_VST = 1193 * MiB;
-constexpr size_t WS_END = 1196 * MiB;
+constexpr size_t WS_WOUT = 84 * MiB;
+constexpr size_t WS_WUP = 117 * MiB;
+constexpr size_t WS_WDN = 292 * MiB;
+constexpr size_t WS_H = 379 * MiB;
+constexpr size_t WS_U = 447 * MiB, SEG_BYTES = 32 * MiB;
+constexpr size_t WS_KC = 607 * MiB, WS_VC = 608 * MiB;
+constexpr size_t WS_Y = 609 * MiB;
+constexpr size_t WS_AB = 674 * MiB;
+constexpr size_t WS_ACT = 708 * MiB;
+constexpr size_t WS_PART = 881 * MiB;
+constexpr size_t WS_ADA = 893 * MiB;
+constexpr size_t WS_VST = 894 * MiB;
+constexpr size_t WS_END = 896 * MiB;
+static_assert(WS_WIN + (size_t)INC * LDW * 2 <= WS_WOUT && WS_WOUT + (size_t)DM * LDW * 2 <= WS_WUP && WS_WUP + (size_t)2 * DFF * LDW * 2 <= WS_WDN && WS_WDN + (size_t)DM * LDACT * 2 <= WS_H, "ws map 1");
+static_assert(WS_H + (size_t)MROWS * LDH * 2 <= WS_U && WS_U + 5 * SEG_BYTES <= WS_KC && WS_Y + (size_t)SEQ * LDH * 2 <= WS_AB && WS_AB + (size_t)128 * 2 * 3 * DFF * 4 <= WS_ACT && WS_ACT + (size_t)SEQ * LDACT * 2 <= WS_PART, "ws map 2");
 constexpr int CW_BAR = 4096;
 constexpr int RING_OFF = 0, RING_BYTES = 131072;
 constexpr int LDSCTL_OFF = RING_BYTES, MISC_OFF = LDSCTL_OFF + 320;
@@ -385,7 +381,7 @@
     float *PART, *ADAV, *VST, *HALO;
 };
 
-__device__ __forceinline__ void tr_item(const float* W, int K, int N, bf16* WT, int k0, int n0, int drow0, LAS float* scr, int lane) {
+__device__ __forceinline__ void tr_item(const float* W, int ldw, int N, bf16* WT, int k0, int n0, int drow0, LAS float* scr, int lane) {
 #pragma unroll 8
     for (int i = 0; i < 32; ++i) { const int kk = 2 * i + (lane >> 5); scr[kk * 33 + (lane & 31)] = W[(size_t)(k0 + kk) * N + n0 + (lane & 31)]; }
     LDS_WAIT(); asm volatile("" ::: "memory");
@@ -393,7 +389,7 @@
 #pragma unroll
     for (int j = 0; j < 4; ++j) { const int n = (lane >> 3) + 8 * j; const LAS float* s = scr + (8 * c) * 33 + n;
         v4u o; o.x = cvtpk(s[0 * 33], s[1 * 33]); o.y = cvtpk(s[2 * 33], s[3 * 33]); o.z = cvtpk(s[4 * 33], s[5 * 33]); o.w = cvtpk(s[6 * 33], s[7 * 33]);
-        *(GAS v4u*)(WT + (size_t)(drow0 + n) * K + k0 + 8 * c) = o; }
+        *(GAS v4u*)(WT + (size_t)(drow0 + n) * ldw + k0 + 8 * c) = o; }
     LDS_WAIT(); asm volatile("" ::: "memory");
 }
 __device__ __forceinline__ void gemv_item(Frame& F, int item) {
@@ -416,7 +412,7 @@
     const int gw = F.vcu * NWAVES + F.wave, NGW = F.G * NWAVES;
     for (int it = gw; it < 96 * GEMV_KS; it += NGW) gemv_item(F, it);
     constexpr int NB_IN = INC / 32, I_IN = (DM / 64) * NB_IN;
-    for (int it = gw; it < I_IN; it += NGW) { const int kb = it / NB_IN, nb = it % NB_IN; tr_item(F.w_in, DM, INC, F.WIN, 64 * kb, 32 * nb, 32 * nb, scr, F.lane); }
+    for (int it = gw; it < I_IN; it += NGW) { const int kb = it / NB_IN, nb = it % NB_IN; tr_item(F.w_in, LDW, INC, F.WIN, 64 * kb, 32 * nb, 32 * nb, scr, F.lane); }
 }
 __device__ __forceinline__ void p1_phase(Frame& F) {
     LAS float* scr = (LAS float*)(F.lds + RING_OFF + F.wave * 16384);
@@ -430,14 +426,14 @@
     constexpr int NB_D = DM / 32, I_D = (DFF / 64) * NB_D;
     for (int it = gw; it < I_O + I_U + I_D; it += NGW) {
         int r = it;
-        if (r < I_O) { const int kb = r / NB_O, nb = r % NB_O; tr_item(F.w_out, DM, DM, F.WOUT, 64 * kb, 32 * nb, 32 * nb, scr, F.lane); continue; } r -= I_O;
+        if (r < I_O) { const int kb = r / NB_O, nb = r % NB_O; tr_item(F.w_out, LDW, DM, F.WOUT, 64 * kb, 32 * nb, 32 * nb, scr, F.lane); continue; } r -= I_O;
         if (r < I_U) { const int kb = r / NB_U, nb = r % NB_U; const int n0 = 32 * nb; const int isg = n0 >= DFF ? 1 : 0; const int f = n0 - isg * DFF;
-                       tr_item(F.w_up, DM, 2 * DFF, F.WUP, 64 * kb, n0, 256 * (f >> 7) + 128 * isg + (f & 127), scr, F.lane); continue; } r -= I_U;
-        { const int kb = r / NB_D, nb = r % NB_D; tr_item(F.w_down, DFF, DM, F.WDN, 64 * kb, 32 * nb, 32 * nb, scr, F.lane); }
+                       tr_item(F.w_up, LDW, 2 * DFF, F.WUP, 64 * kb, n0, 256 * (f >> 7) + 128 * isg + (f & 127), scr, F.lane); continue; } r -= I_U;
+        { const int kb = r / NB_D, nb = r % NB_D; tr_item(F.w_down, LDACT, DM, F.WDN, 64 * kb, 32 * nb, 32 * nb, scr, F.lane); }
     }
 }
 template <bool F32OUT>
-__device__ __forceinline__ void norm_rows(Frame& F, const float* src, void* dst, int nrows, const LAS float* TA, const LAS float* TB) {
+__device__ __forceinline__ void norm_rows(Frame& F, const float* src, void* dst, int ldd, int nrows, const LAS float* TA, const LAS float* TB) {
     const int gw = F.vcu * NWAVES + F.wave, NGW = F.G * NWAVES;
     for (int row = gw; row < nrows; row += NGW) {
         const GAS f32x4* xr = (const GAS f32x4*)(src + (size_t)row * DM) + F.lane;
@@ -446,10 +442,10 @@
         for (int j = 0; j < 16; ++j) { v[j] = xr[64 * j]; ss += (v[j].x * v[j].x + v[j].y * v[j].y) + (v[j].z * v[j].z + v[j].w * v[j].w); }
         ss = wave_sum(ss);
         const float rstd = 1.0f / sqrtf(ss * (1.0f / DM) + EPS);
-        if (F32OUT) { GAS f32x4* o = (GAS f32x4*)((float*)dst + (size_t)row * DM) + F.lane;
+        if (F32OUT) { GAS f32x4* o = (GAS f32x4*)((float*)dst + (size_t)row * ldd) + F.lane;
 #pragma unroll
             for (int j = 0; j < 16; ++j) { const f32x4 a = *(const LAS f32x4*)(TA + 4 * (F.lane + 64 * j)); o[64 * j] = v[j] * rstd * a; } }
-        else { GAS v2u* o = (GAS v2u*)((bf16*)dst + (size_t)row * DM) + F.lane;
+        else { GAS v2u* o = (GAS v2u*)((bf16*)dst + (size_t)row * ldd) + F.lane;
 #pragma unroll
             for (int j = 0; j < 16; ++j) { const f32x4 a = *(const LAS f32x4*)(TA + 4 * (F.lane + 64 * j)), b = *(const LAS f32x4*)(TB + 4 * (F.lane + 64 * j));
                 const f32x4 y = v[j] * rstd * a + b; v2u w; w.x = cvtpk(y.x, y.y); w.y = cvtpk(y.z, y.w); o[64 * j] = w; } }
@@ -462,12 +458,12 @@
 __device__ __forceinline__ void ctx_kv(Frame& F) {
     for (int b = F.vcu; b < 256; b += F.G) {
         const int tm = b >> 6, tn = b & 63, wm = F.wave >> 2, wn = F.wave & 3, g = F.lane >> 4, qi = F.lane & 15;
-        const GAS bf16* Ap = (const GAS bf16*)F.H + (size_t)(SEQ + 64 * tm + 32 * wm + qi) * DM + 8 * g;
-        const GAS bf16* Bp = (const GAS bf16*)F.WIN + (size_t)(KVS + 64 * tn + 16 * wn + qi) * DM + 8 * g;
+        const GAS bf16* Ap = (const GAS bf16*)F.H + (size_t)(SEQ + 64 * tm + 32 * wm + qi) * LDH + 8 * g;
+        const GAS bf16* Bp = (const GAS bf16*)F.WIN + (size_t)(KVS + 64 * tn + 16 * wn + qi) * LDW + 8 * g;
         f32x4 acc0 = {0.f, 0.f, 0.f, 0.f}, acc1 = {0.f, 0.f, 0.f, 0.f};
 #pragma unroll 4
         for (int k = 0; k < DM; k += 32) {
-            const bf16x8 a0 = *(const GAS bf16x8*)(Ap + k), a1 = *(const GAS bf16x8*)(Ap + (size_t)16 * DM + k), bb = *(const GAS bf16x8*)(Bp + k);
+            const bf16x8 a0 = *(const GAS bf16x8*)(Ap + k), a1 = *(const GAS bf16x8*)(Ap + (size_t)16 * LDH + k), bb = *(const GAS bf16x8*)(Bp + k);
             acc0 = __builtin_amdgcn_mfma_f32_16x16x32_bf16(a0, bb, acc0, 0, 0, 0);
             acc1 = __builtin_amdgcn_mfma_f32_16x16x32_bf16(a1, bb, acc1, 0, 0, 0);
         }
@@ -484,27 +480,40 @@
     LAS unsigned char* L = F.lds + RING_OFF;
     LAS f32x2* STAT = (LAS f32x2*)(L + GM_STAT);
     const int tid = F.tid, lane = F.lane, g = lane >> 4, qi = lane & 15;
-    if (tid < 128) { const GAS f32x2* p = (const GAS f32x2*)F.VST + (size_t)(128 * c + tid) * 32; float s = 0.f, s2 = 0.f;
-#pragma unroll 8
-        for (int i = 0; i < 32; ++i) { const f32x2 t = p[i]; s += t.x; s2 += t.y; }
-        const float mean = s * (1.0f / AW), var = s2 * (1.0f / AW) - mean * mean; f32x2 st = {mean, 1.0f / sqrtf(var + EPS)}; STAT[tid] = st; }
+    f32x4 st4[4];
+    { const GAS f32x4* p = (const GAS f32x4*)((const GAS float*)F.VST + ((size_t)(128 * c + (tid >> 2)) * 32 + (tid & 3) * 8) * 2);
+#pragma unroll
+      for (int i = 0; i < 4; ++i) st4[i] = p[i]; }
+    f32x4 wreg[8];
+#pragma unroll
+    for (int i = 0; i < 8; ++i) { const int idx = tid + 512 * i, p = idx >> 5, q4 = idx & 31; wreg[i] = *(const GAS f32x4*)(F.w_s + ((size_t)gch * 128 + p) * 128 + 4 * q4); }
+    const int ch8 = tid & 15, cb = gch * 128 + 8 * ch8;
+    v4u vraw[4];
+#pragma unroll
+    for (int i = 0; i < 4; ++i) vraw[i] = *(const GAS v4u*)(F.V + (size_t)(128 * c + (tid >> 4) + 32 * i) * AW + cb);
+    const f32x4 lg0 = *(const GAS f32x4*)(F.ln_g + cb), lg1 = *(const GAS f32x4*)(F.ln_g + cb + 4), lb0 = *(const GAS f32x4*)(F.ln_b + cb), lb1 = *(const GAS f32x4*)(F.ln_b + cb + 4);
+    v2u gu[8]; float bs[8];
+    const int ocol = 128 * gch + 16 * F.wave + 4 * g;
+#pragma unroll
+    for (int nf = 0; nf < 8; ++nf) { const int p = 16 * nf + qi; gu[nf] = *(const GAS v2u*)(F.U + (size_t)(128 * c + p) * AW + ocol); bs[nf] = F.b_s[gch * 128 + p]; }
+    { float s = 0.f, s2 = 0.f;
+#pragma unroll
+      for (int i = 0; i < 4; ++i) { s += st4[i].x + st4[i].z; s2 += st4[i].y + st4[i].w; }
+      s += __shfl_xor(s, 1); s2 += __shfl_xor(s2, 1); s += __shfl_xor(s, 2); s2 += __shfl_xor(s2, 2);
+      if ((tid & 3) == 0) { const float mean = s * (1.0f / AW), var = s2 * (1.0f / AW) - mean * mean; f32x2 st = {mean, 1.0f / sqrtf(var + EPS)}; STAT[tid >> 2] = st; } }
 #pragma unroll
     for (int i = 0; i < 8; ++i) { const int idx = tid + 512 * i, p = idx >> 5, q4 = idx & 31;
-        const f32x4 w = *(const GAS f32x4*)(F.w_s + ((size_t)gch * 128 + p) * 128 + 4 * q4);
-        v2u o; o.x = cvtpk(w.x, w.y); o.y = cvtpk(w.z, w.w); *(LAS v2u*)(L + GM_WS + p * GM_WS_STRIDE + 8 * q4) = o; }
+        v2u o; o.x = cvtpk(wreg[i].x, wreg[i].y); o.y = cvtpk(wreg[i].z, wreg[i].w); *(LAS v2u*)(L + GM_WS + p * GM_WS_STRIDE + 8 * q4) = o; }
     LDS_WAIT(); __syncthreads();
-    { const int ch8 = tid & 15; const int cb = gch * 128 + 8 * ch8;
-      const f32x4 lg0 = *(const GAS f32x4*)(F.ln_g + cb), lg1 = *(const GAS f32x4*)(F.ln_g + cb + 4), lb0 = *(const GAS f32x4*)(F.ln_b + cb), lb1 = *(const GAS f32x4*)(F.ln_b + cb + 4);
-#pragma unroll
-      for (int i = 0; i < 4; ++i) { const int q = (tid >> 4) + 32 * i;
-          const v4u raw = *(const GAS v4u*)(F.V + (size_t)(128 * c + q) * AW + cb);
-          const f32x2 st = STAT[q]; const float mu = st.x, rs = st.y;
-          v4u o;
-          o.x = cvtpk((bf_lo(raw.x) - mu) * rs * lg0.x + lb0.x, (bf_hi(raw.x) - mu) * rs * lg0.y + lb0.y);
-          o.y = cvtpk((bf_lo(raw.y) - mu) * rs * lg0.z + lb0.z, (bf_hi(raw.y) - mu) * rs * lg0.w + lb0.w);
-          o.z = cvtpk((bf_lo(raw.z) - mu) * rs * lg1.x + lb1.x, (bf_hi(raw.z) - mu) * rs * lg1.y + lb1.y);
-          o.w = cvtpk((bf_lo(raw.w) - mu) * rs * lg1.z + lb1.z, (bf_hi(raw.w) - mu) * rs * lg1.w + lb1.w);
-          *(LAS v4u*)(L + GM_VLN + q * GM_VLN_STRIDE + 16 * ch8) = o; } }
+#pragma unroll
+    for (int i = 0; i < 4; ++i) { const int q = (tid >> 4) + 32 * i; const v4u raw = vraw[i];
+        const f32x2 st = STAT[q]; const float mu = st.x, rs = st.y;
+        v4u o;
+        o.x = cvtpk((bf_lo(raw.x) - mu) * rs * lg0.x + lb0.x, (bf_hi(raw.x) - mu) * rs * lg0.y + lb0.y);
+        o.y = cvtpk((bf_lo(raw.y) - mu) * rs * lg0.z + lb0.z, (bf_hi(raw.y) - mu) * rs * lg0.w + lb0.w);
+        o.z = cvtpk((bf_lo(raw.z) - mu) * rs * lg1.x + lb1.x, (bf_hi(raw.z) - mu) * rs * lg1.y + lb1.y);
+        o.w = cvtpk((bf_lo(raw.w) - mu) * rs * lg1.z + lb1.z, (bf_hi(raw.w) - mu) * rs * lg1.w + lb1.w);
+        *(LAS v4u*)(L + GM_VLN + q * GM_VLN_STRIDE + 16 * ch8) = o; }
     LDS_WAIT(); __syncthreads();
     f32x4 acc[8];
 #pragma unroll
@@ -523,15 +532,13 @@
         }
     }
 #pragma unroll
-    for (int nf = 0; nf < 8; ++nf) { const int p = 16 * nf + qi; const size_t row = (size_t)(128 * c + p); const int col = 128 * gch + 16 * F.wave + 4 * g;
-        const float bs = F.b_s[gch * 128 + p];
-        const v2u gu = *(const GAS v2u*)(F.U + row * AW + col);
-        v2u o; o.x = cvtpk(bf_lo(gu.x) * (acc[nf][0] + bs), bf_hi(gu.x) * (acc[nf][1] + bs)); o.y = cvtpk(bf_lo(gu.y) * (acc[nf][2] + bs), bf_hi(gu.y) * (acc[nf][3] + bs));
-        *(GAS v2u*)(F.Y + row * DM + col) = o; }
+    for (int nf = 0; nf < 8; ++nf) { const int p = 16 * nf + qi; const size_t row = (size_t)(128 * c + p);
+        v2u o; o.x = cvtpk(bf_lo(gu[nf].x) * (acc[nf][0] + bs[nf]), bf_hi(gu[nf].x) * (acc[nf][1] + bs[nf])); o.y = cvtpk(bf_lo(gu[nf].y) * (acc[nf][2] + bs[nf]), bf_hi(gu[nf].y) * (acc[nf][3] + bs[nf]));
+        *(GAS v2u*)(F.Y + row * LDH + ocol) = o; }
     LDS_WAIT(); __syncthreads();
 }
-constexpr int NAK_STRIDE = 272, NAV_STRIDE = 288, NA_KBUF = 64 * NAK_STRIDE, NA_VBUF = 64 * NAV_STRIDE, NA_BUF = NA_KBUF + NA_VBUF;
-static_assert(2 * NA_BUF <= RING_BYTES, "NA LDS");
+constexpr int NAK_STRIDE = 272, NAV_STRIDE = 288, NA_KBUF = 64 * NAK_STRIDE, NA_VBUF = 64 * NAV_STRIDE, NA_BUF = NA_KBUF + NA_VBUF, NA_BIAS = 2 * NA_BUF;
+static_assert(NA_BIAS + 15 * 128 <= RING_BYTES, "NA LDS");
 __device__ __forceinline__ void na_wg_unit(Frame& F, int h, int rp) {
     LAS unsigned char* L = F.lds + RING_OFF;
     const int tid = F.tid, lane = F.lane, g = lane >> 4, qi = lane & 15;
@@ -541,11 +548,15 @@
     const int nsteps = 4 + (kr_hi - kr_lo + 1);
     const int qc = 16 * jb + qi, tq = GW * r + qc;
     const int c0 = min(max(qc - KW / 2, 0), GW - KW);
-    const float SCALE = 0.08838834764831845f, L2E = 1.4426950408889634f;
+    const float L2E = 1.4426950408889634f, CS = 0.08838834764831845f * L2E;
     const GAS bf16* Qp = (const GAS bf16*)F.Q + (size_t)tq * NAW + h * HD + 8 * g;
     bf16x8 qf[4];
 #pragma unroll
     for (int s = 0; s < 4; ++s) qf[s] = *(const GAS bf16x8*)(Qp + 32 * s);
+    for (int i = tid; i < 15 * 32; i += NWAVES * 64) { const int dr = i >> 5, dc = i & 31; ((LAS float*)(L + NA_BIAS))[i] = dc < 31 ? F.rpb[(h * (2 * KH - 1) + dr) * (2 * KW - 1) + dc] * L2E : -INFINITY; }
+    int bidx[16];
+#pragma unroll
+    for (int e = 0; e < 16; ++e) { const int kc = 16 * (e >> 2) + 4 * g + (e & 3); const bool valid = (kc >= c0) && (kc < c0 + KW); bidx[e] = 4 * (valid ? kc - qc + (KW - 1) : 31); }
     f32x4 o[8];
 #pragma unroll
     for (int nf = 0; nf < 8; ++nf) o[nf] = (f32x4){0.f, 0.f, 0.f, 0.f};
@@ -574,45 +585,57 @@
         const bool local = st >= 4; const int kr = kr_lo + st - 4;
         const bool active = !local || (kr >= r0 && kr < r0 + KH);
         if (active) {
-            const int dr = kr - r + (KH - 1);
+            const bool act0 = !local || jb != 3, act1 = !local || jb != 0;
+            const LAS unsigned char* brow = L + NA_BIAS + (local ? (kr - r + (KH - 1)) * 128 : 0);
+            float xs[16];
 #pragma unroll
             for (int half = 0; half < 2; ++half) {
-                if (local && ((jb == 0 && half == 1) || (jb == 3 && half == 0))) continue;
-                const LAS unsigned char* Kt = B + ka_off + 32 * half * NAK_STRIDE;
-                f32x4 s0 = {0.f, 0.f, 0.f, 0.f}, s1 = {0.f, 0.f, 0.f, 0.f};
-#pragma unroll
-                for (int s = 0; s < 4; ++s) {
-                    const bf16x8 k0 = *(const LAS bf16x8*)(Kt + 64 * s), k1 = *(const LAS bf16x8*)(Kt + 16 * NAK_STRIDE + 64 * s);
-                    s0 = __builtin_amdgcn_mfma_f32_16x16x32_bf16(k0, qf[s], s0, 0, 0, 0);
-                    s1 = __builtin_amdgcn_mfma_f32_16x16x32_bf16(k1, qf[s], s1, 0, 0, 0);
+                if (half == 0 ? act0 : act1) {
+                    const LAS unsigned char* Kt = B + ka_off + 32 * half * NAK_STRIDE;
+                    f32x4 s0 = {0.f, 0.f, 0.f, 0.f}, s1 = {0.f, 0.f, 0.f, 0.f};
+#pragma unroll
+                    for (int s = 0; s < 4; ++s) {
+                        const bf16x8 k0 = *(const LAS bf16x8*)(Kt + 64 * s), k1 = *(const LAS bf16x8*)(Kt + 16 * NAK_STRIDE + 64 * s);
+                        s0 = __builtin_amdgcn_mfma_f32_16x16x32_bf16(k0, qf[s], s0, 0, 0, 0);
+                        s1 = __builtin_amdgcn_mfma_f32_16x16x32_bf16(k1, qf[s], s1, 0, 0, 0);
+                    }
+                    if (local) {
+#pragma unroll
+                        for (int e = 0; e < 4; ++e) { xs[8 * half + e] = s0[e] * CS + *(const LAS float*)(brow + bidx[8 * half + e]); xs[8 * half + 4 + e] = s1[e] * CS + *(const LAS float*)(brow + bidx[8 * half + 4 + e]); }
+                    } else {
+#pragma unroll
+                        for (int e = 0; e < 4; ++e) { xs[8 * half + e] = s0[e] * CS; xs[8 * half + 4 + e] = s1[e] * CS; }
+                    }
+                } else {
+#pragma unroll
+                    for (int e = 0; e < 8; ++e) xs[8 * half + e] = -INFINITY;
                 }
-                float xs[8];
-#pragma unroll
-                for (int e = 0; e < 4; ++e) { xs[e] = s0[e] * SCALE; xs[4 + e] = s1[e] * SCALE; }
-                if (local) {
-#pragma unroll
-                    for (int e = 0; e < 8; ++e) { const int kc = 32 * half + 16 * (e >> 2) + 4 * g + (e & 3); const bool valid = (kc >= c0) && (kc < c0 + KW);
-                        const int dc = min(max(kc - qc + (KW - 1), 0), 2 * KW - 2);
-                        const float bias = F.rpb[(h * (2 * KH - 1) + dr) * (2 * KW - 1) + dc];
-                        xs[e] = valid ? xs[e] + bias : -INFINITY; }
-                }
-                float mx = fmaxf(fmaxf(fmaxf(xs[0], xs[1]), fmaxf(xs[2], xs[3])), fmaxf(fmaxf(xs[4], xs[5]), fmaxf(xs[6], xs[7])));
-                mx = fmaxf(mx, __shfl_xor(mx, 16)); mx = fmaxf(mx, __shfl_xor(mx, 32));
-                const float mn = fmaxf(m, mx), alpha = __builtin_amdgcn_exp2f((m - mn) * L2E);
-                float ps = 0.f; float p[8];
-#pragma unroll
-                for (int e = 0; e < 8; ++e) { p[e] = __builtin_amdgcn_exp2f((xs[e] - mn) * L2E); ps += p[e]; }
-                l = l * alpha + ps; m = mn;
+            }
+            float mx = fmaxf(fmaxf(fmaxf(xs[0], xs[1]), fmaxf(xs[2], xs[3])), fmaxf(fmaxf(xs[4], xs[5]), fmaxf(xs[6], xs[7])));
+            mx = fmaxf(mx, fmaxf(fmaxf(fmaxf(xs[8], xs[9]), fmaxf(xs[10], xs[11])), fmaxf(fmaxf(xs[12], xs[13]), fmaxf(xs[14], xs[15]))));
+            mx = fmaxf(mx, __shfl_xor(mx, 16)); mx = fmaxf(mx, __shfl_xor(mx, 32));
+            if (__any(mx > m)) {
+                const float mn = fmaxf(m, mx), alpha = __builtin_amdgcn_exp2f(m - mn);
+                l *= alpha; m = mn;
 #pragma unroll
                 for (int nf = 0; nf < 8; ++nf) o[nf] = o[nf] * alpha;
-                const v4u pw = {cvtpk(p[0], p[1]), cvtpk(p[2], p[3]), cvtpk(p[4], p[5]), cvtpk(p[6], p[7])};
-                const bf16x8 pf = __builtin_bit_cast(bf16x8, pw);
-                const LAS unsigned char* Vt = B + tr_off + 32 * half * NAV_STRIDE;
-#pragma unroll
-                for (int nf = 0; nf < 8; ++nf) {
-                    const s16x4 lo = vtr(Vt + 32 * nf), hi = vtr(Vt + 16 * NAV_STRIDE + 32 * nf);
-                    const bf16x8 vf = (bf16x8){lo[0], lo[1], lo[2], lo[3], hi[0], hi[1], hi[2], hi[3]};
-                    o[nf] = __builtin_amdgcn_mfma_f32_16x16x32_bf16(vf, pf, o[nf], 0, 0, 0);
+            }
+            float ps = 0.f; float p[16];
+#pragma unroll
+            for (int e = 0; e < 16; ++e) { p[e] = __builtin_amdgcn_exp2f(xs[e] - m); ps += p[e]; }
+            l += ps;
+#pragma unroll
+            for (int half = 0; half < 2; ++half) {
+                if (half == 0 ? act0 : act1) {
+                    const v4u pw = {cvtpk(p[8 * half + 0], p[8 * half + 1]), cvtpk(p[8 * half + 2], p[8 * half + 3]), cvtpk(p[8 * half + 4], p[8 * half + 5]), cvtpk(p[8 * half + 6], p[8 * half + 7])};
+                    const bf16x8 pf = __builtin_bit_cast(bf16x8, pw);
+                    const LAS unsigned char* Vt = B + tr_off + 32 * half * NAV_STRIDE;
+#pragma unroll
+                    for (int nf = 0; nf < 8; ++nf) {
+                        const s16x4 lo = vtr(Vt + 32 * nf), hi = vtr(Vt + 16 * NAV_STRIDE + 32 * nf);
+                        const bf16x8 vf = (bf16x8){lo[0], lo[1], lo[2], lo[3], hi[0], hi[1], hi[2], hi[3]};
+                        o[nf] = __builtin_amdgcn_mfma_f32_16x16x32_bf16(vf, pf, o[nf], 0, 0, 0);
+                    }
                 }
             }
         }
@@ -623,7 +646,7 @@
     }
     l += __shfl_xor(l, 16); l += __shfl_xor(l, 32);
     const float inv = 1.0f / l;
-    GAS bf16* Op = (GAS bf16*)F.Y + (size_t)tq * DM + AW + h * HD + 4 * g;
+    GAS bf16* Op = (GAS bf16*)F.Y + (size_t)tq * LDH + AW + h * HD + 4 * g;
 #pragma unroll
     for (int nf = 0; nf < 8; ++nf) { v2u w; w.x = cvtpk(o[nf][0] * inv, o[nf][1] * inv); w.y = cvtpk(o[nf][2] * inv, o[nf][3] * inv); *(GAS v2u*)(Op + 16 * nf) = w; }
 }
@@ -638,7 +661,7 @@
         const f32x4 t = P + w * ao;
         const int row = 64 * bd - 1 + side;
         v2u o; o.x = cvtpk(silu_f(t.x) * gg.x, silu_f(t.y) * gg.y); o.y = cvtpk(silu_f(t.z) * gg.z, silu_f(t.w) * gg.w);
-        *(GAS v2u*)((GAS bf16*)F.ACT + (size_t)row * DFF + f) = o;
+        *(GAS v2u*)((GAS bf16*)F.ACT + (size_t)row * LDACT + f) = o;
     }
 }
 
@@ -657,7 +680,7 @@
     F.conv_w = args.in[16]; F.conv_b = args.in[17]; F.w_down = args.in[18]; F.g_final = args.in[19]; F.out = args.out;
     F.WIN = (bf16*)(ws + WS_WIN); F.WOUT = (bf16*)(ws + WS_WOUT); F.WUP = (bf16*)(ws + WS_WUP); F.WDN = (bf16*)(ws + WS_WDN); F.H = (bf16*)(ws + WS_H);
     F.U = (bf16*)(ws + WS_U); F.V = (bf16*)(ws + WS_U + SEG_BYTES); F.Q = (bf16*)(ws + WS_U + 2 * SEG_BYTES); F.K = (bf16*)(ws + WS_U + 3 * SEG_BYTES); F.VA = (bf16*)(ws + WS_U + 4 * SEG_BYTES);
-    F.KC = (bf16*)(ws + WS_KC); F.VC = (bf16*)(ws + WS_VC); F.Y = (bf16*)(ws + WS_Y); F.AB = (bf16*)(ws + WS_AB); F.GB = (bf16*)(ws + WS_GB); F.ACT = (bf16*)(ws + WS_ACT);
+    F.KC = (bf16*)(ws + WS_KC); F.VC = (bf16*)(ws + WS_VC); F.Y = (bf16*)(ws + WS_Y); F.ACT = (bf16*)(ws + WS_ACT);
     F.PART = (float*)(ws + WS_PART); F.ADAV = (float*)(ws + WS_ADA); F.VST = (float*)(ws + WS_VST); F.HALO = (float*)(ws + WS_AB);
     for (int u = F.tid; u < (LDS_BYTES - LDSCTL_OFF) / 4; u += NWAVES * 64) ((LAS unsigned*)(F.lds + LDSCTL_OFF))[u] = 0u;
     __syncthreads();
@@ -673,17 +696,17 @@
     if (IN(1)) { p1_phase(F); if (BOTH(1)) GRID_BAR(); }
     if (IN(2)) {
         build_tables(F, F.g1, F.ADAV + DM, F.ADAV, TA, TB);
-        norm_rows<false>(F, F.x, F.H, SEQ, TA, TB);
+        norm_rows<false>(F, F.x, F.H, LDH, SEQ, TA, TB);
         __syncthreads();
         build_tables(F, F.g1, F.ADAV + ADA + DM, F.ADAV + ADA, TA, TB);
-        norm_rows<false>(F, F.ctx, F.H + (size_t)SEQ * DM, CTXL, TA, TB);
+        norm_rows<false>(F, F.ctx, F.H + (size_t)SEQ * LDH, LDH, CTXL, TA, TB);
         __syncthreads();
         if (BOTH(2)) GRID_BAR();
     }
     if (IN(3)) {
         ctx_kv(F);
         VM_WAIT(); __syncthreads();
-        pg8::Gemm g{F.H, F.WIN, SEQ, INC, DM}; pg8::StaticOrder S; S.init(SEQ, INC, F.G, (int)blockIdx.x);
+        pg8::Gemm g{F.H, F.WIN, SEQ, INC, DM, LDH, LDW}; pg8::StaticOrder S; S.init(SEQ, INC, F.G, (int)blockIdx.x);
         pg8::EpiIn E{F.U, (size_t)SEG_BYTES / 2, F.VST};
         pg8::gemm_phase<pg8::EpiIn, pg8::StaticOrder, true, true>(F.lds + RING_OFF, g, S, E);
         if (BOTH(3)) GRID_BAR();
@@ -696,33 +719,33 @@
         if (BOTH(4)) GRID_BAR();
     }
     if (IN(5)) {
-        pg8::Gemm g{F.Y, F.WOUT, SEQ, DM, DM}; pg8::StaticOrder S; S.init(SEQ, DM, F.G, (int)blockIdx.x);
+        pg8::Gemm g{F.Y, F.WOUT, SEQ, DM, DM, LDH, LDW}; pg8::StaticOrder S; S.init(SEQ, DM, F.G, (int)blockIdx.x);
         pg8::EpiRes E{F.x, F.out, F.ADAV + 2 * DM};
         pg8::gemm_phase<pg8::EpiRes, pg8::StaticOrder, true, true>(F.lds + RING_OFF, g, S, E);
         if (BOTH(5)) GRID_BAR();
     }
     if (IN(6)) {
         build_tables(F, F.g2, F.ADAV + 4 * DM, F.ADAV + 3 * DM, TA, TB);
-        norm_rows<false>(F, F.out, F.H, SEQ, TA, TB);
+        norm_rows<false>(F, F.out, F.H, LDH, SEQ, TA, TB);
         __syncthreads();
         if (BOTH(6)) GRID_BAR();
     }
     if (IN(7)) {
-        pg8::Gemm g{F.H, F.WUP, SEQ, 2 * DFF, DM}; pg8::StaticOrder S; S.init(SEQ, 2 * DFF, F.G, (int)blockIdx.x);
-        pg8::EpiUpConv E{F.ACT, F.HALO, F.conv_w, F.conv_b, DFF, SEQ};
+        pg8::Gemm g{F.H, F.WUP, SEQ, 2 * DFF, DM, LDH, LDW}; pg8::StaticOrder S; S.init(SEQ, 2 * DFF, F.G, (int)blockIdx.x);
+        pg8::EpiUpConv E{F.ACT, F.HALO, F.conv_w, F.conv_b, DFF, SEQ, LDACT};
         pg8::gemm_phase<pg8::EpiUpConv, pg8::StaticOrder, true, true>(F.lds + RING_OFF, g, S, E);
         if (BOTH(7)) GRID_BAR();
     }
     if (IN(8)) { conv_fix(F); if (BOTH(8)) GRID_BAR(); }
     if (IN(9)) {
-        pg8::Gemm g{F.ACT, F.WDN, SEQ, DM, DFF}; pg8::StaticOrder S; S.init(SEQ, DM, F.G, (int)blockIdx.x);
+        pg8::Gemm g{F.ACT, F.WDN, SEQ, DM, DFF, LDACT, LDACT}; pg8::StaticOrder S; S.init(SEQ, DM, F.G, (int)blockIdx.x);
         pg8::EpiRes E{F.out, F.out, F.ADAV + 5 * DM};
         pg8::gemm_phase<pg8::EpiRes, pg8::StaticOrder, true, true>(F.lds + RING_OFF, g, S, E);
         if (BOTH(9)) GRID_BAR();
     }
     if (IN(10)) {
         build_tables(F, F.g_final, nullptr, nullptr, TA, TB);
-        norm_rows<true>(F, F.out, F.out, SEQ, TA, TB);
+        norm_rows<true>(F, F.out, F.out, DM, SEQ, TA, TB);
     }
 #undef IN
 #undef BOTH
```
